# Kernel optimization log

Hardware: AMD Instinct MI355X
Metric: run time of the kernel (lower is better)

## Reference

```python
"""One inference step (DEPTH layers) of a hybrid autoregressive decoder, serving a prompt group and a sample group with the same weights.

Layer i (pre-RMSNorm, parallel branches, Griffin/Hawk-style gated merge):
  h = rmsnorm(x)
  [q | k | v | idx_q | idx_k | idx_w | ssm_u | gate_att | gate_ssm] = h @ w_in   (one combined input projection)
  branch A: DSA-style sparse GQA attention. Lightning indexer I[t,s] = sum_h w[t,h] relu(q_idx[t,h].k_idx[s]),
            each query keeps top k = min(256, L/4) causal keys and attends over the GATHERED keys (QK-norm + partial rotary).
  branch B: S5 complex-diagonal SSM (groups of 16 channels -> one 64-dim complex state each, ZOH), associative scan, Re(C s)+D u, GELU + half-GLU.
  x += w_o( sigmoid(gate_att) * (A @ w_att_br) + sigmoid(gate_ssm) * (B @ w_ssm_br) )
  x += ConvFFN(rmsnorm(x))   (up-projection -> causal depthwise conv width 3 -> GELU gate * value -> down)
  x += sigmoid(rmsnorm(x) @ w_pg) * rmsnorm(p[i] @ w_ple)   (per-layer input embedding)

Inputs: x_prompt (BATCH, SEQ, D_MODEL); x_sample (DEC_BATCH, DEC_SEQ, D_MODEL);
  cache_k, cache_v (DEPTH, N_POOL, PAGE_SIZE, KV_HEADS, HEAD_DIM) paged; cache_idx_k (DEPTH, N_POOL, PAGE_SIZE, IDX_DIM) paged;
  state_ssm_re, state_ssm_im (DEPTH, DEC_BATCH, SSM_GROUPS, SSM_STATE); state_conv (DEPTH, DEC_BATCH, CONV_W-1, 2*D_FF);
  page_table (DEC_BATCH, N_PAGES) int32; p_prompt (DEPTH, BATCH, SEQ, 256); p_sample (DEPTH, DEC_BATCH, DEC_SEQ, 256); weights.
Output tuple:
  (y_prompt (BATCH,SEQ,D_MODEL), y_sample (DEC_BATCH,DEC_SEQ,D_MODEL),
   k_prompt (DEPTH,BATCH,SEQ,KV_HEADS,HEAD_DIM), v_prompt (same), idx_k_prompt (DEPTH,BATCH,SEQ,IDX_DIM),
   ssm_re_prompt, ssm_im_prompt (DEPTH,BATCH,SSM_GROUPS,SSM_STATE), conv_prompt (DEPTH,BATCH,CONV_W-1,2*D_FF),
   k_sample (DEPTH,DEC_BATCH,DEC_SEQ,KV_HEADS,HEAD_DIM), v_sample (same), idx_k_sample (DEPTH,DEC_BATCH,DEC_SEQ,IDX_DIM),
   ssm_re_sample, ssm_im_sample (DEPTH,DEC_BATCH,SSM_GROUPS,SSM_STATE), conv_sample (DEPTH,DEC_BATCH,CONV_W-1,2*D_FF))
"""
import functools
import jax, jax.numpy as jnp
from jax import lax
import numpy as np

D_MODEL = 2048
BATCH = 16
SEQ = 2048
DEPTH = 1
DEC_BATCH = 32
DEC_SEQ = 4
PAST_LEN = 16384
PAGE_SIZE = 128

ATT_HEADS = 8
KV_HEADS = 2
HEAD_DIM = 128
GROUP = ATT_HEADS // KV_HEADS
ROT_DIM = HEAD_DIM // 4
ROPE_THETA = 500000.0
IDX_HEADS = 16
IDX_DIM = 64
IDX_ROT_DIM = IDX_DIM // 4
IDX_SCALE = (IDX_HEADS ** -0.5) * (IDX_DIM ** -0.5)
TOPK_MAX = 256
Q_BLOCK = 128
SSM_WIDTH = 512
SSM_GROUP = 16
SSM_GROUPS = SSM_WIDTH // SSM_GROUP
SSM_STATE = 64
D_FF = 5504
CONV_W = 3
PLE_DIM = 256
EPS = 1e-6

ATT_Q_W = ATT_HEADS * HEAD_DIM
ATT_KV_W = KV_HEADS * HEAD_DIM
IDX_Q_W = IDX_HEADS * IDX_DIM
IN_SIZES = (ATT_Q_W, ATT_KV_W, ATT_KV_W, IDX_Q_W, IDX_DIM, IDX_HEADS, SSM_WIDTH, D_MODEL, D_MODEL)
IN_SPLITS = tuple(int(s) for s in np.cumsum(IN_SIZES)[:-1])
IN_WIDTH = int(sum(IN_SIZES))


F32 = jnp.float32


def rmsnorm(x, g):
    xf = x.astype(F32)
    y = xf * lax.rsqrt(jnp.mean(xf * xf, axis=-1, keepdims=True) + EPS)
    return (y * g.astype(F32)).astype(x.dtype)


def partial_rope(x, pos, rot_dim):
    half = rot_dim // 2
    inv_freq = ROPE_THETA ** (-jnp.arange(half, dtype=F32) / half)
    ang = pos.astype(F32)[:, None] * inv_freq[None, :]
    cos = jnp.cos(ang)[:, None, :]
    sin = jnp.sin(ang)[:, None, :]
    xr = x[..., :rot_dim].astype(F32)
    x1, x2 = xr[..., :half], xr[..., half:]
    rot = jnp.concatenate([x1 * cos - x2 * sin, x2 * cos + x1 * sin], axis=-1).astype(x.dtype)
    return jnp.concatenate([rot, x[..., rot_dim:]], axis=-1)


def indexer_scores(iq, iw, ik):
    qk = jnp.einsum('bthd,bsd->bths', iq, ik, preferred_element_type=F32)
    return jnp.einsum('bth,bths->bts', iw.astype(F32), jax.nn.relu(qk))


def sparse_attend(q, k_sel, v_sel, valid):
    B, T = q.shape[0], q.shape[1]
    qg = q.reshape(B, T, KV_HEADS, GROUP, HEAD_DIM)
    s = jnp.einsum('btgrd,btkgd->btgrk', qg, k_sel, preferred_element_type=F32) * (HEAD_DIM ** -0.5)
    s = jnp.where(valid[:, :, None, None, :], s, -jnp.inf)
    p = jax.nn.softmax(s, axis=-1)
    o = jnp.einsum('btgrk,btkgd->btgrd', p.astype(v_sel.dtype), v_sel)
    return o.reshape(B, T, ATT_Q_W)


def gather_rows(src, idx):
    return jax.vmap(lambda s, i: s[i])(src, idx)


def prompt_sparse_attention(q, k, v, iq, ik, iw):
    B, T = q.shape[0], q.shape[1]
    topk = min(TOPK_MAX, T // 4)
    n_blk = T // Q_BLOCK
    key_pos = jnp.arange(T)

    def block(i):
        t0 = i * Q_BLOCK
        qb = lax.dynamic_slice_in_dim(q, t0, Q_BLOCK, axis=1)
        iqb = lax.dynamic_slice_in_dim(iq, t0, Q_BLOCK, axis=1)
        iwb = lax.dynamic_slice_in_dim(iw, t0, Q_BLOCK, axis=1)
        qpos = t0 + jnp.arange(Q_BLOCK)
        sc = indexer_scores(iqb, iwb, ik)
        sc = jnp.where((key_pos[None, :] <= qpos[:, None])[None], sc, -jnp.inf)
        _, idx = lax.top_k(sc, topk)
        valid = idx <= qpos[None, :, None]
        return sparse_attend(qb, gather_rows(k, idx), gather_rows(v, idx), valid)

    out = lax.map(block, jnp.arange(n_blk))
    return jnp.transpose(out, (1, 0, 2, 3)).reshape(B, T, ATT_Q_W)


def sample_sparse_attention(q, k, v, iq, ik, iw, cache_k, cache_v, cache_ik, page_table):
    B, T = q.shape[0], q.shape[1]
    past = page_table.shape[1] * PAGE_SIZE
    L = past + T
    topk = min(TOPK_MAX, L // 4)
    ik_past = cache_ik[page_table].reshape(B, past, IDX_DIM)
    ik_all = jnp.concatenate([ik_past, ik.astype(ik_past.dtype)], axis=1)
    qpos = past + jnp.arange(T)
    key_pos = jnp.arange(L)
    sc = indexer_scores(iq, iw, ik_all)
    sc = jnp.where((key_pos[None, :] <= qpos[:, None])[None], sc, -jnp.inf)
    _, idx = lax.top_k(sc, topk)
    valid = idx <= qpos[None, :, None]
    in_past = idx < past
    pidx = jnp.minimum(idx, past - 1)
    phys = jnp.take_along_axis(page_table, (pidx // PAGE_SIZE).reshape(B, -1), axis=1).reshape(pidx.shape)
    rows = phys * PAGE_SIZE + pidx % PAGE_SIZE
    flat_k = cache_k.reshape(-1, KV_HEADS, HEAD_DIM)
    flat_v = cache_v.reshape(-1, KV_HEADS, HEAD_DIM)
    nidx = jnp.clip(idx - past, 0, T - 1)
    sel = in_past[..., None, None]
    k_sel = jnp.where(sel, flat_k[rows], gather_rows(k, nidx).astype(flat_k.dtype))
    v_sel = jnp.where(sel, flat_v[rows], gather_rows(v, nidx).astype(flat_v.dtype))
    return sparse_attend(q.astype(k_sel.dtype), k_sel, v_sel, valid).astype(q.dtype)


def complex_affine_combine(e1, e2):
    a1r, a1i, b1r, b1i = e1
    a2r, a2i, b2r, b2i = e2
    ar = a2r * a1r - a2i * a1i
    ai = a2r * a1i + a2i * a1r
    br = a2r * b1r - a2i * b1i + b2r
    bi = a2r * b1i + a2i * b1r + b2i
    return (ar, ai, br, bi)


def s5_branch(u, s0_re, s0_im, lw):
    B, T = u.shape[0], u.shape[1]
    ug = u.reshape(B, T, SSM_GROUPS, SSM_GROUP).astype(F32)
    a_re = lw['ssm_a_re'].astype(F32)
    a_im = lw['ssm_a_im'].astype(F32)
    dt = jnp.exp(lw['ssm_log_dt'].astype(F32))[:, None]
    mag = jnp.exp(a_re * dt)
    ang = a_im * dt
    ab_re, ab_im = mag * jnp.cos(ang), mag * jnp.sin(ang)
    den = a_re * a_re + a_im * a_im
    f_re = ((ab_re - 1.0) * a_re + ab_im * a_im) / den
    f_im = (ab_im * a_re - (ab_re - 1.0) * a_im) / den
    b_re = lw['ssm_b_re'].astype(F32)
    b_im = lw['ssm_b_im'].astype(F32)
    bb_re = f_re[..., None] * b_re - f_im[..., None] * b_im
    bb_im = f_re[..., None] * b_im + f_im[..., None] * b_re
    bu_re = jnp.einsum('btgc,gnc->btgn', ug, bb_re)
    bu_im = jnp.einsum('btgc,gnc->btgn', ug, bb_im)
    a_seq_re = jnp.broadcast_to(ab_re[None, None], (1, T, SSM_GROUPS, SSM_STATE))
    a_seq_im = jnp.broadcast_to(ab_im[None, None], (1, T, SSM_GROUPS, SSM_STATE))
    acum_re, acum_im, s_re, s_im = lax.associative_scan(
        complex_affine_combine, (a_seq_re, a_seq_im, bu_re, bu_im), axis=1)
    x0r = s0_re.astype(F32)[:, None]
    x0i = s0_im.astype(F32)[:, None]
    s_re = s_re + acum_re * x0r - acum_im * x0i
    s_im = s_im + acum_re * x0i + acum_im * x0r
    y = (jnp.einsum('btgn,gcn->btgc', s_re, lw['ssm_c_re'].astype(F32))
         - jnp.einsum('btgn,gcn->btgc', s_im, lw['ssm_c_im'].astype(F32))
         + ug * lw['ssm_d'].astype(F32).reshape(SSM_GROUPS, SSM_GROUP))
    y = y.reshape(B, T, SSM_WIDTH).astype(u.dtype)
    z = jax.nn.gelu(y, approximate=True)
    z = z * jax.nn.sigmoid(z @ lw['w_glu'])
    return z, s_re[:, -1], s_im[:, -1]


def conv_ffn(h, conv0, lw):
    T = h.shape[1]
    up = h @ lw['w_up']
    ext = jnp.concatenate([conv0.astype(up.dtype), up], axis=1)
    cw = lw['conv_w']
    c = sum(ext[:, j:j + T] * cw[j] for j in range(CONV_W)) + lw['conv_b']
    gate, val = jnp.split(c, 2, axis=-1)
    out = (jax.nn.gelu(gate, approximate=True) * val) @ lw['w_down']
    return out, ext[:, -(CONV_W - 1):]


def decoder_layer(x, p, pos, attend, s0_re, s0_im, conv0, lw):
    B, T, _ = x.shape
    h = rmsnorm(x, lw['g_mix'])
    proj = h @ lw['w_in']
    q, k, v, iq, ik, iw, u, ga, gs = jnp.split(proj, IN_SPLITS, axis=-1)
    q = partial_rope(rmsnorm(q.reshape(B, T, ATT_HEADS, HEAD_DIM), lw['g_q']), pos, ROT_DIM)
    k = partial_rope(rmsnorm(k.reshape(B, T, KV_HEADS, HEAD_DIM), lw['g_k']), pos, ROT_DIM)
    v = v.reshape(B, T, KV_HEADS, HEAD_DIM)
    iq = partial_rope(iq.reshape(B, T, IDX_HEADS, IDX_DIM), pos, IDX_ROT_DIM)
    ik = partial_rope(ik.reshape(B, T, 1, IDX_DIM), pos, IDX_ROT_DIM).reshape(B, T, IDX_DIM)
    iw = iw * IDX_SCALE
    o_att = attend(q, k, v, iq, ik, iw)
    z, s_re, s_im = s5_branch(u, s0_re, s0_im, lw)
    merged = (jax.nn.sigmoid(ga) * (o_att @ lw['w_att_br'])
              + jax.nn.sigmoid(gs) * (z @ lw['w_ssm_br']))
    x = x + merged @ lw['w_o']
    f, conv_new = conv_ffn(rmsnorm(x, lw['g_ffn']), conv0, lw)
    x = x + f
    ple = rmsnorm(p @ lw['w_ple'], lw['g_ple'])
    x = x + jax.nn.sigmoid(rmsnorm(x, lw['g_pg']) @ lw['w_pg']) * ple
    return x, k, v, ik, s_re, s_im, conv_new


def setup_inputs(seed: int = 0) -> dict:
    key = jax.random.key(seed)
    ks = iter(jax.random.split(key, 48))

    def nrm(shape, scale):
        return jax.random.normal(next(ks), shape, F32) * scale

    n_pages = PAST_LEN // PAGE_SIZE
    n_pool = (DEC_BATCH * n_pages * 5) // 4
    page_table = jax.random.permutation(next(ks), n_pool)[:DEC_BATCH * n_pages]
    page_table = page_table.reshape(DEC_BATCH, n_pages).astype(jnp.int32)
    log_dt = jax.random.uniform(next(ks), (DEPTH, SSM_GROUPS), F32, float(np.log(1e-3)), float(np.log(1e-1)))
    a_im = jnp.pi * jnp.arange(SSM_STATE, dtype=F32)[None, None, :] + nrm((DEPTH, SSM_GROUPS, SSM_STATE), 0.01)
    return {
        'x_prompt': nrm((BATCH, SEQ, D_MODEL), 1.0),
        'x_sample': nrm((DEC_BATCH, DEC_SEQ, D_MODEL), 1.0),
        'cache_k': nrm((DEPTH, n_pool, PAGE_SIZE, KV_HEADS, HEAD_DIM), 1.0),
        'cache_v': nrm((DEPTH, n_pool, PAGE_SIZE, KV_HEADS, HEAD_DIM), 1.0),
        'cache_idx_k': nrm((DEPTH, n_pool, PAGE_SIZE, IDX_DIM), 1.0),
        'state_ssm_re': nrm((DEPTH, DEC_BATCH, SSM_GROUPS, SSM_STATE), 0.1),
        'state_ssm_im': nrm((DEPTH, DEC_BATCH, SSM_GROUPS, SSM_STATE), 0.1),
        'state_conv': nrm((DEPTH, DEC_BATCH, CONV_W - 1, 2 * D_FF), 0.5),
        'page_table': page_table,
        'p_prompt': nrm((DEPTH, BATCH, SEQ, PLE_DIM), 1.0),
        'p_sample': nrm((DEPTH, DEC_BATCH, DEC_SEQ, PLE_DIM), 1.0),
        'g_mix': 1.0 + nrm((DEPTH, D_MODEL), 0.05),
        'w_in': nrm((DEPTH, D_MODEL, IN_WIDTH), D_MODEL ** -0.5),
        'g_q': 1.0 + nrm((DEPTH, HEAD_DIM), 0.05),
        'g_k': 1.0 + nrm((DEPTH, HEAD_DIM), 0.05),
        'ssm_a_re': -0.5 + nrm((DEPTH, SSM_GROUPS, SSM_STATE), 0.01),
        'ssm_a_im': a_im,
        'ssm_log_dt': log_dt,
        'ssm_b_re': nrm((DEPTH, SSM_GROUPS, SSM_STATE, SSM_GROUP), (2 * SSM_GROUP) ** -0.5),
        'ssm_b_im': nrm((DEPTH, SSM_GROUPS, SSM_STATE, SSM_GROUP), (2 * SSM_GROUP) ** -0.5),
        'ssm_c_re': nrm((DEPTH, SSM_GROUPS, SSM_GROUP, SSM_STATE), (2 * SSM_STATE) ** -0.5),
        'ssm_c_im': nrm((DEPTH, SSM_GROUPS, SSM_GROUP, SSM_STATE), (2 * SSM_STATE) ** -0.5),
        'ssm_d': nrm((DEPTH, SSM_WIDTH), 1.0),
        'w_glu': nrm((DEPTH, SSM_WIDTH, SSM_WIDTH), SSM_WIDTH ** -0.5),
        'w_att_br': nrm((DEPTH, ATT_Q_W, D_MODEL), ATT_Q_W ** -0.5),
        'w_ssm_br': nrm((DEPTH, SSM_WIDTH, D_MODEL), SSM_WIDTH ** -0.5),
        'w_o': nrm((DEPTH, D_MODEL, D_MODEL), D_MODEL ** -0.5),
        'g_ffn': 1.0 + nrm((DEPTH, D_MODEL), 0.05),
        'w_up': nrm((DEPTH, D_MODEL, 2 * D_FF), D_MODEL ** -0.5),
        'conv_w': nrm((DEPTH, CONV_W, 2 * D_FF), CONV_W ** -0.5),
        'conv_b': nrm((DEPTH, 2 * D_FF), 0.02),
        'w_down': nrm((DEPTH, D_FF, D_MODEL), D_FF ** -0.5),
        'w_ple': nrm((DEPTH, PLE_DIM, D_MODEL), PLE_DIM ** -0.5),
        'g_ple': 1.0 + nrm((DEPTH, D_MODEL), 0.05),
        'g_pg': 1.0 + nrm((DEPTH, D_MODEL), 0.05),
        'w_pg': nrm((DEPTH, D_MODEL, D_MODEL), D_MODEL ** -0.5),
    }


def reference(x_prompt, x_sample, cache_k, cache_v, cache_idx_k, state_ssm_re, state_ssm_im, state_conv,
              page_table, p_prompt, p_sample, g_mix, w_in, g_q, g_k, ssm_a_re, ssm_a_im, ssm_log_dt,
              ssm_b_re, ssm_b_im, ssm_c_re, ssm_c_im, ssm_d, w_glu, w_att_br, w_ssm_br, w_o, g_ffn,
              w_up, conv_w, conv_b, w_down, w_ple, g_ple, g_pg, w_pg):
    Bp, Tp = x_prompt.shape[0], x_prompt.shape[1]
    Ts = x_sample.shape[1]
    past = page_table.shape[1] * PAGE_SIZE
    pos_prompt = jnp.arange(Tp)
    pos_sample = past + jnp.arange(Ts)
    xp, xs = x_prompt, x_sample
    kp, vp, ikp, srp, sip, cvp = [], [], [], [], [], []
    ks_, vs_, iks, srs, sis, cvs = [], [], [], [], [], []
    for i in range(DEPTH):
        lw = dict(g_mix=g_mix[i], w_in=w_in[i], g_q=g_q[i], g_k=g_k[i],
                  ssm_a_re=ssm_a_re[i], ssm_a_im=ssm_a_im[i], ssm_log_dt=ssm_log_dt[i],
                  ssm_b_re=ssm_b_re[i], ssm_b_im=ssm_b_im[i], ssm_c_re=ssm_c_re[i], ssm_c_im=ssm_c_im[i],
                  ssm_d=ssm_d[i], w_glu=w_glu[i], w_att_br=w_att_br[i], w_ssm_br=w_ssm_br[i], w_o=w_o[i],
                  g_ffn=g_ffn[i], w_up=w_up[i], conv_w=conv_w[i], conv_b=conv_b[i], w_down=w_down[i],
                  w_ple=w_ple[i], g_ple=g_ple[i], g_pg=g_pg[i], w_pg=w_pg[i])
        zs = jnp.zeros((Bp, SSM_GROUPS, SSM_STATE), F32)
        zc = jnp.zeros((Bp, CONV_W - 1, 2 * D_FF), xp.dtype)
        xp, k1, v1, ik1, sr1, si1, cv1 = decoder_layer(
            xp, p_prompt[i], pos_prompt, prompt_sparse_attention, zs, zs, zc, lw)
        kp.append(k1); vp.append(v1); ikp.append(ik1); srp.append(sr1); sip.append(si1); cvp.append(cv1)
        attend_s = functools.partial(sample_sparse_attention, cache_k=cache_k[i], cache_v=cache_v[i],
                                     cache_ik=cache_idx_k[i], page_table=page_table)
        xs, k2, v2, ik2, sr2, si2, cv2 = decoder_layer(
            xs, p_sample[i], pos_sample, attend_s, state_ssm_re[i], state_ssm_im[i], state_conv[i], lw)
        ks_.append(k2); vs_.append(v2); iks.append(ik2); srs.append(sr2); sis.append(si2); cvs.append(cv2)
    return (xp, xs,
            jnp.stack(kp, 0), jnp.stack(vp, 0), jnp.stack(ikp, 0),
            jnp.stack(srp, 0), jnp.stack(sip, 0), jnp.stack(cvp, 0),
            jnp.stack(ks_, 0), jnp.stack(vs_, 0), jnp.stack(iks, 0),
            jnp.stack(srs, 0), jnp.stack(sis, 0), jnp.stack(cvs, 0))
```

## Files before the change

### kernel.hip

```cpp
#include <hip/hip_runtime.h>
#include <cstdio>
#include <cstdint>

#define LAS __attribute__((address_space(3)))
#define GAS __attribute__((address_space(1)))
typedef unsigned short bf16_t;
typedef short bf16x8 __attribute__((ext_vector_type(8)));
typedef short bf16x4 __attribute__((ext_vector_type(4)));
typedef float f32x4 __attribute__((ext_vector_type(4)));
typedef float f32x2 __attribute__((ext_vector_type(2)));
typedef float f32x16 __attribute__((ext_vector_type(16)));
typedef unsigned u32x4 __attribute__((ext_vector_type(4)));
typedef unsigned u32x2 __attribute__((ext_vector_type(2)));
typedef unsigned long long u64;

constexpr int DM = 2048, NB = 16, SEQ = 2048, DB = 32, DT = 4, PAST = 16384, PAGE = 128, NPG = 128;
constexpr int TP = NB * SEQ, TS = DB * DT, MR = TP + TS, MP = 33024;
constexpr int NH = 8, NKV = 2, HD = 128, IH = 16, IDD = 64;
constexpr int SSMW = 512, SG = 32, SN = 64;
constexpr int DFF = 5504, DFF2 = 11008, PLE = 256;
constexpr int INW = 7248, INWP = 7424;
constexpr int C_Q = 0, C_K = 1024, C_V = 1280, C_IQ = 1536, C_IK = 2560, C_IW = 2624, C_U = 2640, C_GA = 3152, C_GS = 5200;
constexpr float EPS = 1e-6f, IDX_SCALE = 0.03125f;
constexpr int SSM_L = 32, SSM_NCH = SEQ / SSM_L;
constexpr int SLEN = PAST + DT, SSTR = 16400;

constexpr size_t O_Y = 0;
constexpr size_t O_KP = (size_t)MR * DM;
constexpr size_t O_VP = O_KP + (size_t)TP * 256;
constexpr size_t O_IKP = O_VP + (size_t)TP * 256;
constexpr size_t O_SRP = O_IKP + (size_t)TP * 64;
constexpr size_t O_SIP = O_SRP + (size_t)NB * SG * SN;
constexpr size_t O_CVP = O_SIP + (size_t)NB * SG * SN;
constexpr size_t O_KS = O_CVP + (size_t)NB * 2 * DFF2;
constexpr size_t O_VS = O_KS + (size_t)TS * 256;
constexpr size_t O_IKS = O_VS + (size_t)TS * 256;
constexpr size_t O_SRS = O_IKS + (size_t)TS * 64;
constexpr size_t O_SIS = O_SRS + (size_t)DB * SG * SN;
constexpr size_t O_CVS = O_SIS + (size_t)DB * SG * SN;
constexpr size_t O_END = O_CVS + (size_t)DB * 2 * DFF2;
static_assert(O_END == 87572480, "output size");

constexpr size_t MiB = 1u << 20;
constexpr size_t al(size_t x) { return (x + MiB - 1) & ~(MiB - 1); }
constexpr size_t WS_CTL = 0, CTL_ZERO_BYTES = MiB;
constexpr size_t WS_RT = WS_CTL + MiB;
constexpr size_t WS_SSC = WS_RT + MiB;
constexpr size_t WS_WIN = WS_SSC + MiB;
constexpr size_t WS_WGLU = WS_WIN + al((size_t)INWP * DM * 2);
constexpr size_t WS_WATT = WS_WGLU + al((size_t)512 * 512 * 2);
constexpr size_t WS_WSSM = WS_WATT + al((size_t)DM * 1024 * 2);
constexpr size_t WS_WO = WS_WSSM + al((size_t)DM * 512 * 2);
constexpr size_t WS_WUP = WS_WO + al((size_t)DM * DM * 2);
constexpr size_t WS_WDN = WS_WUP + al((size_t)DFF2 * DM * 2);
constexpr size_t WS_WPLE = WS_WDN + al((size_t)DM * DFF * 2);
constexpr size_t WS_WPG = WS_WPLE + al((size_t)DM * PLE * 2);
constexpr size_t WS_H = WS_WPG + al((size_t)DM * DM * 2);
constexpr size_t WS_PBF = WS_H + al((size_t)MP * DM * 2);
constexpr size_t WS_PLER = WS_PBF + al((size_t)MP * PLE * 2);
constexpr size_t WS_RSP = WS_PLER + al((size_t)MP * DM * 2);
constexpr size_t WS_A0 = WS_RSP + MiB;
constexpr size_t WS_PROJ = WS_A0;
constexpr size_t WS_QN = WS_PROJ + al((size_t)MP * INWP * 2);
constexpr size_t WS_KN = WS_QN + al((size_t)MP * 1024 * 2);
constexpr size_t WS_VB = WS_KN + al((size_t)MP * 256 * 2);
constexpr size_t WS_IQ = WS_VB + al((size_t)MP * 256 * 2);
constexpr size_t WS_IKR = WS_IQ + al((size_t)MP * 1024 * 2);
constexpr size_t WS_IW = WS_IKR + al((size_t)MP * 64 * 2);
constexpr size_t WS_SC = WS_IW + al((size_t)MP * 16 * 4);
constexpr size_t WS_SSC2 = WS_SC + al((size_t)NB * SEQ * SEQ * 4);
constexpr size_t WS_BM = WS_SSC2 + al((size_t)TS * SSTR * 4);
constexpr size_t WS_SIDX = WS_BM + al((size_t)TP * 32 * 8);
constexpr size_t WS_OATT = WS_SIDX + MiB;
constexpr size_t WS_Z = WS_OATT + al((size_t)MP * 1024 * 2);
constexpr size_t WS_Z2 = WS_Z + al((size_t)MP * 512 * 2);
constexpr size_t WS_SE = WS_Z2 + al((size_t)MP * 512 * 2);
constexpr size_t WS_SIN = WS_SE + al((size_t)NB * SSM_NCH * SG * SN * 8);
constexpr size_t WS_MRG = WS_SIN + al((size_t)NB * SSM_NCH * SG * SN * 8);
constexpr size_t WS_A_END = WS_MRG + al((size_t)MP * DM * 2);
constexpr size_t WS_UP = WS_A0;
constexpr size_t WS_ACT = WS_UP + al((size_t)MP * DFF2 * 2);
constexpr size_t WS_B_END = WS_ACT + al((size_t)MP * DFF * 2);
constexpr size_t WS_END = WS_A_END > WS_B_END ? WS_A_END : WS_B_END;
static_assert(WS_END < (size_t)2600 * MiB, "d_ws map too large");
constexpr size_t SSC_ABAR = 0, SSC_A32 = 16384, SSC_BBT = 32768, SSC_CMT = 32768 + 131072, SSC_END = SSC_CMT + 131072;
static_assert(SSC_END <= MiB, "ssc");
constexpr int CW_BAR = 4096;

constexpr int RING_BYTES = 131072;
constexpr int LDSCTL_OFF = RING_BYTES, MISC_OFF = LDSCTL_OFF + 320;
constexpr int LDS_BYTES = 147456;
constexpr int NWAVES = 8;

__device__ __forceinline__ unsigned cvt_pk_bf16(float lo, float hi) { unsigned r; asm volatile("v_cvt_pk_bf16_f32 %0, %1, %2" : "=v"(r) : "v"(lo), "v"(hi)); return r; }
__device__ __forceinline__ float bf_lo(unsigned w) { return __uint_as_float(w << 16); }
__device__ __forceinline__ float bf_hi(unsigned w) { return __uint_as_float(w & 0xffff0000u); }
__device__ __forceinline__ float bf2f(bf16_t x) { return __uint_as_float(((unsigned)x) << 16); }
__device__ __forceinline__ float sigmoidf_(float x) { return __builtin_amdgcn_rcpf(1.0f + __expf(-x)); }
__device__ __forceinline__ float gelu_tanh(float y) { const float t = 1.5957691216057308f * (y + 0.044715f * y * y * y); return y * __builtin_amdgcn_rcpf(1.0f + __expf(-t)); }
__device__ __forceinline__ float wave_sum(float v) {
#pragma unroll
    for (int o = 1; o < 64; o <<= 1) v += __shfl_xor(v, o);
    return v;
}
#define LDS_WAIT() asm volatile("s_waitcnt lgkmcnt(0)" ::: "memory")
#define VM_WAIT() asm volatile("s_waitcnt vmcnt(0)" ::: "memory")
namespace pg8 {
#define PG8_LAS __attribute__((address_space(3)))
constexpr int BM = 256, BK = 64, HALF = 128, HTB = HALF * BK * 2  , STAGE_BYTES = 8 * HTB, NXCD = 8, WGM = 8;

__host__ __device__ __forceinline__ int lds_byte(int r, int c) { const int st = (r >> 4) * 2 + (c >> 5), rr = r & 15, cc = c & 31, ob = rr * 64 + cc * 2; return st * 1024 + (ob ^ (((ob >> 9) & 1) << 5)); }
__host__ __device__ __forceinline__ void stage_rc(int b, int& R, int& C) { const int st = b / 1024, sb = b % 1024, swz = sb ^ (((sb >> 9) & 1) << 5); R = (st >> 1) * 16 + swz / 64; C = (st & 1) * 32 + (swz % 64) / 2; }
__host__ __device__ __forceinline__ int perm32(int rho) { const int n = rho >> 4, i = rho & 15; return 8 * (i >> 2) + 4 * n + (i & 3); }

struct Unit { int pm, pn; };
struct Gemm { const bf16_t* A; const bf16_t* Bt; int M, N, K, lda; };

struct StaticOrder {
    int nM, nN, nwg, G, c;
    __host__ __device__ void init(int M, int N, int G_, int c_) { nM = M / BM; nN = N / BM; nwg = nM * nN; G = G_; c = c_; }
    __host__ __device__ bool next(int i, Unit& u) const {
        const long L = (long)i * G + c; if (L >= nwg) return false;
        int wgid = (int)L; { const int q = nwg / NXCD, r = nwg % NXCD, xcd = wgid % NXCD, off = wgid / NXCD; wgid = (xcd < r ? xcd * (q + 1) : r * (q + 1) + (xcd - r) * q) + off; }
        const int nig = WGM * nN, gid = wgid / nig, fm = gid * WGM, gsz = (nM - fm) < WGM ? (nM - fm) : WGM;
        u.pm = fm + ((wgid % nig) % gsz); u.pn = (wgid % nig) / gsz; return true;
    }
    __device__ __forceinline__ void a_ready(const Unit&) const {}
    __device__ __forceinline__ void done(const Unit&) const {}
};
template <class Epi, class Sched, bool ALIGN_EPI = false, bool SP2 = false>
__device__ __forceinline__ void gemm_phase(PG8_LAS unsigned char* lds, const Gemm g, const Sched& S, const Epi& E) {
    const int tid = threadIdx.x, wid = __builtin_amdgcn_readfirstlane(tid >> 6), lane = tid & 63, wr = wid >> 2, wc = wid & 3, fr = lane & 15, fq = lane >> 4;
    const int K = g.K, nt = K / BK;
    unsigned voffA[2], voffB[2];
#pragma unroll
    for (int i = 0; i < 2; ++i) { int R, C; stage_rc(tid * 16 + i * 8192, R, C); const int Rb = Epi::PERM ? ((R & ~31) + perm32(R & 31)) : R;
        voffA[i] = (unsigned)(R * g.lda + C) * 2u; voffB[i] = (unsigned)(Rb * K + C) * 2u; }
    const size_t kstep = (size_t)(BK * 2);
    const size_t hstepB = (size_t)HALF * K * 2, hstepA = (size_t)HALF * g.lda * 2;
    const size_t tstepB = 2 * hstepB, tstepA = 2 * hstepA;
    const unsigned ldsw = (unsigned)wid * 1024u;
    const int aoff = lds_byte(wr * 64 + fr, fq * 8), boff = lds_byte(wc * 32 + fr, fq * 8);
#define PG8_SA(b, h) (((b) * 2 + (h)) * HTB)
#define PG8_SB(b, h) ((4 + (b) * 2 + (h)) * HTB)
#define PG8_STAGE(bufoff, gbase, voff) do { _Pragma("unroll") for (int _i = 0; _i < 2; ++_i) \
        __builtin_amdgcn_global_load_lds((const unsigned*)((const char*)(gbase) + (voff)[_i]), (PG8_LAS unsigned*)(lds + (bufoff) + ldsw + _i * 8192), 16, 0, 0); } while (0)
#define PG8_LDA(dst, b, h) do { _Pragma("unroll") for (int m = 0; m < 4; ++m) _Pragma("unroll") for (int k = 0; k < 2; ++k) dst[m][k] = *(const PG8_LAS bf16x8*)(lds + PG8_SA(b, h) + aoff + m * 2048 + k * 1024); } while (0)
#define PG8_LDB(dst, b, h) do { _Pragma("unroll") for (int n = 0; n < 2; ++n) _Pragma("unroll") for (int k = 0; k < 2; ++k) dst[n][k] = *(const PG8_LAS bf16x8*)(lds + PG8_SB(b, h) + boff + n * 2048 + k * 1024); } while (0)
#define PG8_MMA(ai, bj, At, Bt) do { __builtin_amdgcn_s_setprio(1); _Pragma("unroll") for (int m = 0; m < 4; ++m) _Pragma("unroll") for (int n = 0; n < 2; ++n) _Pragma("unroll") for (int k = 0; k < 2; ++k) \
        acc[ai][bj][m][n] = __builtin_amdgcn_mfma_f32_16x16x32_bf16(Bt[n][k], At[m][k], acc[ai][bj][m][n], 0, 0, 0); __builtin_amdgcn_s_setprio(0); } while (0)
#define PG8_WAIT_V(n) asm volatile("s_waitcnt vmcnt(" #n ")" ::: "memory")
#define PG8_WAIT_L(n) asm volatile("s_waitcnt lgkmcnt(" #n ")" ::: "memory")
#define PG8_BAR __builtin_amdgcn_s_barrier()
#define PG8_SCHED __builtin_amdgcn_sched_barrier(0)
    Unit cur, nxt; int ui = 0;
    if (!S.next(0, cur)) return;
    f32x4 acc[2][2][4][2];
#pragma unroll
    for (int a = 0; a < 2; ++a)
#pragma unroll
        for (int b = 0; b < 2; ++b)
#pragma unroll
            for (int m = 0; m < 4; ++m)
#pragma unroll
                for (int n = 0; n < 2; ++n) acc[a][b][m][n] = (f32x4){0.f, 0.f, 0.f, 0.f};
    bf16x8 At[4][2], B0[2][2], B1[2][2];
    const char* cA = (const char*)g.A + (size_t)cur.pm * tstepA; const char* cB = (const char*)g.Bt + (size_t)cur.pn * tstepB;
    S.a_ready(cur);
    if constexpr (SP2) {
        PG8_STAGE(PG8_SB(0, 0), cB, voffB); PG8_STAGE(PG8_SB(0, 1), cB + hstepB, voffB); PG8_STAGE(PG8_SA(0, 0), cA, voffA); PG8_STAGE(PG8_SA(0, 1), cA + hstepA, voffA);
        if (wr == 1) PG8_BAR;
        PG8_WAIT_V(2); PG8_BAR;
        PG8_STAGE(PG8_SB(1, 0), cB + kstep, voffB); PG8_STAGE(PG8_SA(1, 0), cA + kstep, voffA); PG8_STAGE(PG8_SB(1, 1), cB + hstepB + kstep, voffB);
        PG8_WAIT_V(6); PG8_BAR;
    } else {
        PG8_STAGE(PG8_SB(0, 0), cB, voffB); PG8_STAGE(PG8_SA(0, 0), cA, voffA); PG8_STAGE(PG8_SB(0, 1), cB + hstepB, voffB); PG8_STAGE(PG8_SA(0, 1), cA + hstepA, voffA);
        if (wr == 1) PG8_BAR;
        PG8_WAIT_V(4); PG8_BAR;
        PG8_STAGE(PG8_SB(1, 0), cB + kstep, voffB); PG8_STAGE(PG8_SA(1, 0), cA + kstep, voffA); PG8_STAGE(PG8_SB(1, 1), cB + hstepB + kstep, voffB);
        PG8_WAIT_V(6); PG8_BAR;
    }
    for (;;) {
        const bool has_next = S.next(ui + 1, nxt);
        const char* nA = has_next ? (const char*)g.A + (size_t)nxt.pm * tstepA : cA; const char* nB = has_next ? (const char*)g.Bt + (size_t)nxt.pn * tstepB : cB;
        for (int t = 0; t < nt; t += 2) {
            const bool last = (t == nt - 2);
            const char* a1 = cA + (size_t)(t + 1) * kstep;
            const char* a2 = last ? nA : cA + (size_t)(t + 2) * kstep; const char* b2 = last ? nB : cB + (size_t)(t + 2) * kstep;
            const char* a3 = a2 + kstep; const char* b3 = b2 + kstep;
            if (last && has_next) S.a_ready(nxt);
            if constexpr (SP2) {
            PG8_LDB(B0, 0, 0); PG8_LDB(B1, 0, 1); PG8_SCHED; PG8_LDA(At, 0, 0); PG8_STAGE(PG8_SA(1, 1), a1 + hstepA, voffA);
            PG8_WAIT_V(8); PG8_WAIT_L(0); PG8_BAR; PG8_MMA(0, 0, At, B0); PG8_MMA(0, 1, At, B1); PG8_BAR; PG8_SCHED;
            PG8_LDA(At, 0, 1); PG8_STAGE(PG8_SB(0, 0), b2, voffB); PG8_STAGE(PG8_SB(0, 1), b2 + hstepB, voffB); PG8_STAGE(PG8_SA(0, 0), a2, voffA);
            PG8_WAIT_V(8); PG8_WAIT_L(0); PG8_BAR; PG8_MMA(1, 0, At, B0); PG8_MMA(1, 1, At, B1); PG8_BAR; PG8_SCHED;
            PG8_LDB(B0, 1, 0); PG8_LDB(B1, 1, 1); PG8_SCHED; PG8_LDA(At, 1, 0); PG8_STAGE(PG8_SA(0, 1), a2 + hstepA, voffA);
            PG8_WAIT_V(8); PG8_WAIT_L(0); PG8_BAR; PG8_MMA(0, 0, At, B0); PG8_MMA(0, 1, At, B1); PG8_BAR; PG8_SCHED;
            PG8_LDA(At, 1, 1); PG8_STAGE(PG8_SB(1, 0), b3, voffB); PG8_STAGE(PG8_SB(1, 1), b3 + hstepB, voffB); PG8_STAGE(PG8_SA(1, 0), a3, voffA);
            PG8_WAIT_V(8); PG8_WAIT_L(0); PG8_BAR; PG8_MMA(1, 0, At, B0); PG8_MMA(1, 1, At, B1); PG8_BAR; PG8_SCHED;
            } else {
            PG8_LDB(B0, 0, 0); PG8_SCHED; PG8_LDA(At, 0, 0); PG8_STAGE(PG8_SA(1, 1), a1 + hstepA, voffA);
            PG8_WAIT_L(8); PG8_BAR; PG8_WAIT_L(0); PG8_MMA(0, 0, At, B0); PG8_BAR; PG8_SCHED;
            PG8_LDB(B1, 0, 1); PG8_STAGE(PG8_SB(0, 0), b2, voffB);
            PG8_BAR; PG8_WAIT_L(0); PG8_MMA(0, 1, At, B1); PG8_BAR;
            PG8_LDA(At, 0, 1); PG8_STAGE(PG8_SA(0, 0), a2, voffA);
            PG8_BAR; PG8_WAIT_L(0); PG8_MMA(1, 0, At, B0); PG8_BAR; PG8_SCHED;
            PG8_STAGE(PG8_SB(0, 1), b2 + hstepB, voffB);
            PG8_WAIT_V(6); PG8_BAR; PG8_MMA(1, 1, At, B1); PG8_BAR;
            PG8_LDB(B0, 1, 0); PG8_SCHED; PG8_LDA(At, 1, 0); PG8_STAGE(PG8_SA(0, 1), a2 + hstepA, voffA);
            PG8_WAIT_L(8); PG8_BAR; PG8_WAIT_L(0); PG8_MMA(0, 0, At, B0); PG8_BAR; PG8_SCHED;
            PG8_LDB(B1, 1, 1); PG8_STAGE(PG8_SB(1, 0), b3, voffB);
            PG8_BAR; PG8_WAIT_L(0); PG8_MMA(0, 1, At, B1); PG8_BAR;
            PG8_LDA(At, 1, 1); PG8_STAGE(PG8_SA(1, 0), a3, voffA);
            PG8_BAR; PG8_WAIT_L(0); PG8_MMA(1, 0, At, B0); PG8_BAR; PG8_SCHED;
            PG8_STAGE(PG8_SB(1, 1), b3 + hstepB, voffB);
            PG8_WAIT_V(6); PG8_BAR; PG8_MMA(1, 1, At, B1); PG8_BAR;
            }
        }
        if constexpr (ALIGN_EPI) { if (wr == 0) PG8_BAR; }
        if constexpr (!Epi::AFTER_DRAIN) { E(acc, cur, wr, wc, fr, fq); S.done(cur); }
        if (!has_next) break;
#pragma unroll
        for (int a = 0; a < 2; ++a)
#pragma unroll
            for (int b = 0; b < 2; ++b)
#pragma unroll
                for (int m = 0; m < 4; ++m)
#pragma unroll
                    for (int n = 0; n < 2; ++n) acc[a][b][m][n] = (f32x4){0.f, 0.f, 0.f, 0.f};
        cur = nxt; cA = nA; cB = nB; ++ui;
        if constexpr (ALIGN_EPI) { if (wr == 1) PG8_BAR; }
    }
    PG8_WAIT_V(0);
    if constexpr (!ALIGN_EPI) { if (wr == 0) PG8_BAR; }
    PG8_BAR;
    if constexpr (Epi::AFTER_DRAIN) { E.fused(acc, cur, wr, wc, fr, fq, lds, wid, lane); S.done(cur); }
#undef PG8_SA
#undef PG8_SB
#undef PG8_STAGE
#undef PG8_LDA
#undef PG8_LDB
#undef PG8_MMA
#undef PG8_WAIT_V
#undef PG8_WAIT_L
#undef PG8_BAR
#undef PG8_SCHED
}
}
#define EPI_ROWS_BEGIN  _Pragma("unroll") for (int ai = 0; ai < 2; ++ai) _Pragma("unroll") for (int m = 0; m < 4; ++m) { const int row = u.pm * 256 + ai * 128 + wr * 64 + m * 16 + fr;
#define EPI_ROWS_END    }
__device__ __forceinline__ u32x4 pack8(const f32x4 a, const f32x4 b) { u32x4 w; w.x = cvt_pk_bf16(a[0], a[1]); w.y = cvt_pk_bf16(a[2], a[3]); w.z = cvt_pk_bf16(b[0], b[1]); w.w = cvt_pk_bf16(b[2], b[3]); return w; }
__device__ __forceinline__ void unpack8(const u32x4 w, f32x4& a, f32x4& b) { a = (f32x4){bf_lo(w.x), bf_hi(w.x), bf_lo(w.y), bf_hi(w.y)}; b = (f32x4){bf_lo(w.z), bf_hi(w.z), bf_lo(w.w), bf_hi(w.w)}; }
__device__ __forceinline__ f32x4 sig4(const f32x4 x) { return (f32x4){sigmoidf_(x[0]), sigmoidf_(x[1]), sigmoidf_(x[2]), sigmoidf_(x[3])}; }

__device__ __forceinline__ void ssq_add(float* ssq, int row, float part, int fq) { part += __shfl_xor(part, 16); part += __shfl_xor(part, 32); if (fq == 0) atomicAdd(ssq + row, part); }
__device__ __forceinline__ float sq4(const f32x4 a) { return (a[0] * a[0] + a[1] * a[1]) + (a[2] * a[2] + a[3] * a[3]); }
template <int RS, bool SSQ> struct EpiStoreBf16 {
    static constexpr bool PERM = true, AFTER_DRAIN = false;
    bf16_t* O; int ldc; const float* rs; float* ssq;
    __device__ __forceinline__ void operator()(const f32x4 (&acc)[2][2][4][2], const pg8::Unit& u, int wr, int wc, int fr, int fq) const {
        const int col0 = u.pn * 256 + wc * 32 + 8 * fq;
        EPI_ROWS_BEGIN
            bf16_t* rowp = O + (size_t)row * ldc + col0;
            float sc = 1.f; if (RS == 1) sc = rs[row]; if (RS == 2) sc = 1.0f / sqrtf(rs[row] * (1.f / DM) + EPS);
            float part = 0.f;
#pragma unroll
            for (int bj = 0; bj < 2; ++bj) { const f32x4 v0 = acc[ai][bj][m][0] * sc, v1 = acc[ai][bj][m][1] * sc; if (SSQ) part += sq4(v0) + sq4(v1); *(u32x4*)(rowp + bj * 128) = pack8(v0, v1); }
            if (SSQ) ssq_add(ssq, row, part, fq);
        EPI_ROWS_END
    }
};
struct EpiGlu {
    static constexpr bool PERM = true, AFTER_DRAIN = false;
    const bf16_t* Z; bf16_t* O; int ldc;
    __device__ __forceinline__ void operator()(const f32x4 (&acc)[2][2][4][2], const pg8::Unit& u, int wr, int wc, int fr, int fq) const {
        const int col0 = u.pn * 256 + wc * 32 + 8 * fq;
        EPI_ROWS_BEGIN
#pragma unroll
            for (int bj = 0; bj < 2; ++bj) { const size_t o = (size_t)row * ldc + col0 + bj * 128; f32x4 z0, z1; unpack8(*(const u32x4*)(Z + o), z0, z1);
                *(u32x4*)(O + o) = pack8(z0 * sig4(acc[ai][bj][m][0]), z1 * sig4(acc[ai][bj][m][1])); }
        EPI_ROWS_END
    }
};
template <bool ADD> struct EpiGate {
    static constexpr bool PERM = true, AFTER_DRAIN = false;
    const bf16_t* Gt; int ldg; bf16_t* O; int ldc;
    __device__ __forceinline__ void operator()(const f32x4 (&acc)[2][2][4][2], const pg8::Unit& u, int wr, int wc, int fr, int fq) const {
        const int col0 = u.pn * 256 + wc * 32 + 8 * fq;
        EPI_ROWS_BEGIN
#pragma unroll
            for (int bj = 0; bj < 2; ++bj) { f32x4 g0, g1; unpack8(*(const u32x4*)(Gt + (size_t)row * ldg + col0 + bj * 128), g0, g1);
                f32x4 r0 = sig4(g0) * acc[ai][bj][m][0], r1 = sig4(g1) * acc[ai][bj][m][1]; bf16_t* op = O + (size_t)row * ldc + col0 + bj * 128;
                if (ADD) { f32x4 o0, o1; unpack8(*(const u32x4*)op, o0, o1); r0 += o0; r1 += o1; }
                *(u32x4*)op = pack8(r0, r1); }
        EPI_ROWS_END
    }
};
struct EpiResidBf {
    static constexpr bool PERM = true, AFTER_DRAIN = false;
    bf16_t* X; float* ssq;
    __device__ __forceinline__ void operator()(const f32x4 (&acc)[2][2][4][2], const pg8::Unit& u, int wr, int wc, int fr, int fq) const {
        const int col0 = u.pn * 256 + wc * 32 + 8 * fq;
        EPI_ROWS_BEGIN
            bf16_t* rowp = X + (size_t)row * DM + col0; float part = 0.f;
#pragma unroll
            for (int bj = 0; bj < 2; ++bj) { f32x4 x0, x1; unpack8(*(const u32x4*)(rowp + bj * 128), x0, x1); x0 += acc[ai][bj][m][0]; x1 += acc[ai][bj][m][1]; part += sq4(x0) + sq4(x1); *(u32x4*)(rowp + bj * 128) = pack8(x0, x1); }
            ssq_add(ssq, row, part, fq);
        EPI_ROWS_END
    }
};
struct EpiPg {
    static constexpr bool PERM = false, AFTER_DRAIN = false;
    float* out; const bf16_t* x2; const bf16_t* pr; const float* ssq2; const float* ssqp; const float* gp;
    __device__ __forceinline__ void operator()(const f32x4 (&acc)[2][2][4][2], const pg8::Unit& u, int wr, int wc, int fr, int fq) const {
        const int col0 = u.pn * 256 + wc * 32 + 4 * fq;
        f32x4 gv[2][2];
#pragma unroll
        for (int bj = 0; bj < 2; ++bj)
#pragma unroll
            for (int n = 0; n < 2; ++n) gv[bj][n] = *(const f32x4*)(gp + col0 + bj * 128 + n * 16);
        EPI_ROWS_BEGIN
            if (row < MR) { const float r2 = 1.0f / sqrtf(ssq2[row] * (1.f / DM) + EPS), rp = 1.0f / sqrtf(ssqp[row] * (1.f / DM) + EPS);
                float* o = out + (size_t)row * DM + col0; const bf16_t* p = pr + (size_t)row * DM + col0; const bf16_t* xx = x2 + (size_t)row * DM + col0;
#pragma unroll
                for (int bj = 0; bj < 2; ++bj)
#pragma unroll
                    for (int n = 0; n < 2; ++n) { const u32x2 w = *(const u32x2*)(p + bj * 128 + n * 16); const f32x4 pv = (f32x4){bf_lo(w.x), bf_hi(w.x), bf_lo(w.y), bf_hi(w.y)};
                        const u32x2 xw = *(const u32x2*)(xx + bj * 128 + n * 16); const f32x4 xv = (f32x4){bf_lo(xw.x), bf_hi(xw.x), bf_lo(xw.y), bf_hi(xw.y)};
                        *(f32x4*)(o + bj * 128 + n * 16) = xv + sig4(acc[ai][bj][m][n] * r2) * pv * gv[bj][n] * rp; } }
        EPI_ROWS_END
    }
};
#define XB_TMO      128
#define XB_XCNT(j)  (256  + 64 * (j))
#define XB_XSUB(j)  (1280 + 64 * (j))
#define XB_XGEN(j)  (2304 + 64 * (j))
#define XB_TOP      3328
#define XB_TOPGEN   3392
#define XCD_BAR_WORDS 3456
#define XB_SPIN_CAP (1u << 18)

__device__ __forceinline__ unsigned xb_ld(unsigned* p)              { return __hip_atomic_load(p, __ATOMIC_RELAXED, __HIP_MEMORY_SCOPE_AGENT); }
__device__ __forceinline__ unsigned xb_add(unsigned* p, unsigned v) { return __hip_atomic_fetch_add(p, v, __ATOMIC_RELAXED, __HIP_MEMORY_SCOPE_AGENT); }
__device__ __forceinline__ unsigned xb_xcc_id() { return (unsigned)__builtin_amdgcn_s_getreg((3 << 11) | 20) & 0xFu; }
#define XB_SPIN(cond, bar) do { unsigned _sp = 0; while (cond) { __builtin_amdgcn_s_sleep(1); \
    if ((++_sp & 255u) == 0u) { if (xb_ld(&(bar)[XB_TMO])) break; if (_sp > XB_SPIN_CAP) { atomicAdd(&(bar)[XB_TMO], 1u); break; } } } } while (0)

struct XcdBarrier {
    unsigned* bar; unsigned x;
    volatile LAS unsigned* st;
};

__device__ __forceinline__ XcdBarrier xcd_barrier_post(unsigned* bar, volatile LAS unsigned* st) {
    XcdBarrier b; b.bar = bar; b.x = xb_xcc_id(); b.st = st;
    if (threadIdx.x == 0) (void)xb_add(&bar[XB_XCNT(b.x)], 1u);
    return b;
}
__device__ __forceinline__ void xcd_barrier_complete(unsigned* bar, unsigned x, unsigned& nloc, unsigned& nx) {
    const unsigned G = gridDim.x * gridDim.y * gridDim.z;
    unsigned sum, cnt, mine, sp = 0u;
    for (;;) {
        sum = 0u; cnt = 0u; mine = 0u;
#pragma unroll
        for (unsigned j = 0; j < 16; ++j) { const unsigned c = xb_ld(&bar[XB_XCNT(j)]); sum += c; cnt += (c > 0u) ? 1u : 0u; mine = (j == x) ? c : mine; }
        if (sum == G) break;
        __builtin_amdgcn_s_sleep(1);
        if ((++sp & 255u) == 0u) { if (xb_ld(&bar[XB_TMO])) break; if (sp > XB_SPIN_CAP) { atomicAdd(&bar[XB_TMO], 1u); break; } }
    }
    nloc = mine > 0u ? mine : 1u; nx = cnt > 0u ? cnt : 1u;
}

__device__ __forceinline__ void xcd_barrier(const XcdBarrier& b) {
    asm volatile("s_waitcnt vmcnt(0)" ::: "memory");
    __syncthreads();
    if (threadIdx.x == 0) {
        unsigned* bar = b.bar;
        __builtin_amdgcn_s_waitcnt(0);
        unsigned nloc = b.st[0], nx = b.st[1];
        if (nloc == 0u) { xcd_barrier_complete(bar, b.x, nloc, nx); b.st[0] = nloc; b.st[1] = nx; }
        const unsigned old = xb_add(&bar[XB_XSUB(b.x)], 1u);
        const unsigned gen = old / nloc;
        if (old + 1u == (gen + 1u) * nloc) {
            __builtin_amdgcn_fence(__ATOMIC_RELEASE, "agent");
            asm volatile("s_waitcnt vmcnt(0)" ::: "memory");
            const unsigned og = xb_add(&bar[XB_TOP], 1u);
            const unsigned tg = og / nx;
            if (og + 1u == (tg + 1u) * nx) xb_add(&bar[XB_TOPGEN], 1u);
            else XB_SPIN(xb_ld(&bar[XB_TOPGEN]) == tg, bar);
            __builtin_amdgcn_fence(__ATOMIC_ACQUIRE, "agent");
            xb_add(&bar[XB_XGEN(b.x)], 1u);
            asm volatile("s_waitcnt vmcnt(0)" ::: "memory");
        } else {
            XB_SPIN(xb_ld(&bar[XB_XGEN(b.x)]) == gen, bar);
            __builtin_amdgcn_fence(__ATOMIC_ACQUIRE, "agent");
            asm volatile("s_waitcnt vmcnt(0)" ::: "memory");
        }
    }
    __syncthreads();
}
__device__ __forceinline__ void cexp_d(double re, double im, int k, double& ore, double& oim) {
    const double sc = 1.0 / (double)(1ull << k); const double zr = re * sc, zi = im * sc;
    double tr = 1.0, ti = 0.0, sr = 1.0, si = 0.0;
#pragma unroll 1
    for (int n = 1; n <= 12; ++n) { const double inv = 1.0 / (double)n; const double nr = (tr * zr - ti * zi) * inv, ni = (tr * zi + ti * zr) * inv; tr = nr; ti = ni; sr += tr; si += ti; }
#pragma unroll 1
    for (int i = 0; i < k; ++i) { const double nr = sr * sr - si * si, ni = 2.0 * sr * si; sr = nr; si = ni; }
    ore = sr; oim = si;
}

__device__ __forceinline__ void transpose_item(const float* __restrict__ W, int K, int N, bf16_t* __restrict__ WT, int nblk, LAS float* scr, int item, int lane, const float* __restrict__ gk = nullptr) {
    const int kb = item / nblk, nb = item % nblk, k0 = 64 * kb, n0 = 32 * nb;
    const int nn = n0 + (lane & 31); const bool ok = nn < N;
#pragma unroll 8
    for (int i = 0; i < 32; ++i) { const int kk = 2 * i + (lane >> 5); float w = ok ? W[(size_t)(k0 + kk) * N + nn] : 0.f; if (gk) w *= gk[k0 + kk]; scr[kk * 33 + (lane & 31)] = w; }
    LDS_WAIT(); asm volatile("" ::: "memory");
    const int c = lane & 7;
#pragma unroll
    for (int j = 0; j < 4; ++j) { const int n = (lane >> 3) + 8 * j; const LAS float* s = scr + (8 * c) * 33 + n;
        u32x4 o; o.x = cvt_pk_bf16(s[0 * 33], s[1 * 33]); o.y = cvt_pk_bf16(s[2 * 33], s[3 * 33]); o.z = cvt_pk_bf16(s[4 * 33], s[5 * 33]); o.w = cvt_pk_bf16(s[6 * 33], s[7 * 33]);
        *(u32x4*)(WT + (size_t)(n0 + n) * K + k0 + 8 * c) = o; }
    LDS_WAIT(); asm volatile("" ::: "memory");
}
__device__ __forceinline__ void row_to_bf16_rstd(const float* __restrict__ xrow, bf16_t* __restrict__ orow, float* __restrict__ rs, int lane) {
    const f32x4* xr = (const f32x4*)xrow + lane;
    f32x4 v[8]; float s = 0.f;
#pragma unroll
    for (int j = 0; j < 8; ++j) { v[j] = xr[64 * j]; s += (v[j].x * v[j].x + v[j].y * v[j].y) + (v[j].z * v[j].z + v[j].w * v[j].w); }
    s = wave_sum(s);
    u32x2* o8 = (u32x2*)orow + lane;
#pragma unroll
    for (int j = 0; j < 8; ++j) { u32x2 w; w.x = cvt_pk_bf16(v[j].x, v[j].y); w.y = cvt_pk_bf16(v[j].z, v[j].w); o8[64 * j] = w; }
    if (lane == 0) *rs = 1.0f / sqrtf(s * (1.f / DM) + EPS);
}
__device__ __forceinline__ void ld16bf(const bf16_t* p, float (&v)[16]) {
    const u32x4 a = *(const u32x4*)p, b = *(const u32x4*)(p + 8);
    v[0] = bf_lo(a.x); v[1] = bf_hi(a.x); v[2] = bf_lo(a.y); v[3] = bf_hi(a.y); v[4] = bf_lo(a.z); v[5] = bf_hi(a.z); v[6] = bf_lo(a.w); v[7] = bf_hi(a.w);
    v[8] = bf_lo(b.x); v[9] = bf_hi(b.x); v[10] = bf_lo(b.y); v[11] = bf_hi(b.y); v[12] = bf_lo(b.z); v[13] = bf_hi(b.z); v[14] = bf_lo(b.w); v[15] = bf_hi(b.w);
}
__device__ __forceinline__ void st16bf(bf16_t* p, const float (&v)[16]) {
    u32x4 a, b; a.x = cvt_pk_bf16(v[0], v[1]); a.y = cvt_pk_bf16(v[2], v[3]); a.z = cvt_pk_bf16(v[4], v[5]); a.w = cvt_pk_bf16(v[6], v[7]);
    b.x = cvt_pk_bf16(v[8], v[9]); b.y = cvt_pk_bf16(v[10], v[11]); b.z = cvt_pk_bf16(v[12], v[13]); b.w = cvt_pk_bf16(v[14], v[15]);
    *(u32x4*)p = a; *(u32x4*)(p + 8) = b;
}
__device__ __forceinline__ void st16f(float* p, const float (&v)[16]) {
#pragma unroll
    for (int j = 0; j < 4; ++j) *(f32x4*)(p + 4 * j) = (f32x4){v[4 * j], v[4 * j + 1], v[4 * j + 2], v[4 * j + 3]};
}
__device__ __forceinline__ void norm_rope128(float (&v)[16], int sub, const float* __restrict__ g, const float* __restrict__ rt) {
    float ss = 0.f;
#pragma unroll
    for (int e = 0; e < 16; ++e) ss += v[e] * v[e];
    ss += __shfl_xor(ss, 1); ss += __shfl_xor(ss, 2); ss += __shfl_xor(ss, 4);
    const float rstd = 1.0f / sqrtf(ss * (1.f / 128.f) + EPS);
#pragma unroll
    for (int e = 0; e < 16; ++e) v[e] = v[e] * rstd * g[sub * 16 + e];
#pragma unroll
    for (int e = 0; e < 16; ++e) { const float o = __shfl_xor(v[e], 1); const float c = rt[e], s = rt[16 + e];
        const float r0 = v[e] * c - o * s, r1 = v[e] * c + o * s;
        v[e] = sub == 0 ? r0 : (sub == 1 ? r1 : v[e]); }
}
__device__ __forceinline__ void rope64(float (&v)[16], const float* __restrict__ rt) {
#pragma unroll
    for (int i = 0; i < 8; ++i) { const float c = rt[32 + i], s = rt[40 + i]; const float x1 = v[i], x2 = v[8 + i]; v[i] = x1 * c - x2 * s; v[8 + i] = x2 * c + x1 * s; }
}
__device__ __forceinline__ void ta_row(int row, int lane, const bf16_t* __restrict__ proj, const float* __restrict__ RT, const float* __restrict__ gq, const float* __restrict__ gk,
                                       bf16_t* __restrict__ qn, bf16_t* __restrict__ kn, bf16_t* __restrict__ vb, bf16_t* __restrict__ iqr, bf16_t* __restrict__ ikr, float* __restrict__ iws, float* __restrict__ out) {
    const bf16_t* pr = proj + (size_t)row * INWP;
    const int pi = row < TP ? (row & (SEQ - 1)) : SEQ + ((row - TP) & 3);
    const float* rt = RT + pi * 48;
    const bool isp = row < TP; const int rs = isp ? row : row - TP;
    float v[16];
    ld16bf(pr + C_Q + 16 * lane, v); norm_rope128(v, lane & 7, gq, rt); st16bf(qn + (size_t)row * 1024 + 16 * lane, v);
    { const int l = lane & 15; ld16bf(pr + C_K + 16 * l, v); norm_rope128(v, l & 7, gk, rt);
      if (lane < 16) { st16bf(kn + (size_t)row * 256 + 16 * l, v); st16f(out + (isp ? O_KP : O_KS) + (size_t)rs * 256 + 16 * l, v); } }
    if (lane < 16) { ld16bf(pr + C_V + 16 * lane, v); *(u32x4*)(vb + (size_t)row * 256 + 16 * lane) = *(const u32x4*)(pr + C_V + 16 * lane); *(u32x4*)(vb + (size_t)row * 256 + 16 * lane + 8) = *(const u32x4*)(pr + C_V + 16 * lane + 8);
      st16f(out + (isp ? O_VP : O_VS) + (size_t)rs * 256 + 16 * lane, v); }
    ld16bf(pr + C_IQ + 16 * lane, v); if ((lane & 3) == 0) rope64(v, rt); st16bf(iqr + (size_t)row * 1024 + 16 * lane, v);
    if (lane < 4) { ld16bf(pr + C_IK + 16 * lane, v); if (lane == 0) rope64(v, rt); st16bf(ikr + (size_t)row * 64 + 16 * lane, v); st16f(out + (isp ? O_IKP : O_IKS) + (size_t)rs * 64 + 16 * lane, v); }
    if (lane < 16) iws[(size_t)row * 16 + lane] = bf2f(pr[C_IW + lane]) * IDX_SCALE;
}
__device__ __forceinline__ bf16x8 as_bf16x8(const u32x4 w) { return __builtin_bit_cast(bf16x8, w); }
__device__ __forceinline__ void idx_load_a(const bf16_t* __restrict__ iqr, size_t row0, int lane, bf16x8 (&a)[4]) {
    const int rho = lane & 31, h = lane >> 5; const int tok = (rho >> 2) & 1, head = (rho & 3) + 4 * (rho >> 3);
    const bf16_t* p = iqr + (row0 + tok) * 1024 + head * 64 + 8 * h;
#pragma unroll
    for (int kk = 0; kk < 4; ++kk) a[kk] = *(const bf16x8*)(p + 16 * kk);
}
__device__ __forceinline__ float idx_reduce(const f32x16& acc, const f32x4 (&wv)[4]) {
    float s = 0.f;
#pragma unroll
    for (int r = 0; r < 16; ++r) s += wv[r >> 2][r & 3] * fmaxf(acc[r], 0.f);
    return s;
}
__device__ __forceinline__ void idx_prompt_block(int b, int qb, int wave, int lane, const bf16_t* __restrict__ iqr, const bf16_t* __restrict__ ikr, const float* __restrict__ iws, float* __restrict__ sc) {
    const int h = lane >> 5, kl = lane & 31;
    bf16x8 a[4][4]; f32x4 wv[4][4]; size_t rowi[4];
#pragma unroll
    for (int i = 0; i < 4; ++i) { const size_t row0 = (size_t)b * SEQ + 64 * qb + 2 * (4 * wave + i); rowi[i] = row0 + h; idx_load_a(iqr, row0, lane, a[i]);
#pragma unroll
        for (int j = 0; j < 4; ++j) wv[i][j] = *(const f32x4*)(iws + (row0 + h) * 16 + 4 * j); }
    const int ntile = 2 * qb + 2;
    const bf16_t* kp = ikr + ((size_t)b * SEQ + kl) * 64 + 8 * h;
    bf16x8 bc[4], bn[4];
#pragma unroll
    for (int kk = 0; kk < 4; ++kk) bc[kk] = *(const bf16x8*)(kp + 16 * kk);
    for (int kt = 0; kt < ntile; ++kt) {
        if (kt + 1 < ntile) {
#pragma unroll
            for (int kk = 0; kk < 4; ++kk) bn[kk] = *(const bf16x8*)(kp + (size_t)(kt + 1) * 32 * 64 + 16 * kk); }
#pragma unroll
        for (int i = 0; i < 4; ++i) { f32x16 acc = {};
#pragma unroll
            for (int kk = 0; kk < 4; ++kk) acc = __builtin_amdgcn_mfma_f32_32x32x16_bf16(a[i][kk], bc[kk], acc, 0, 0, 0);
            sc[rowi[i] * SEQ + 32 * kt + kl] = idx_reduce(acc, wv[i]); }
#pragma unroll
        for (int kk = 0; kk < 4; ++kk) bc[kk] = bn[kk];
    }
}
__device__ __forceinline__ void idx_sample_unit(int b, int c, int wave, int lane, const bf16_t* __restrict__ iqr, const bf16_t* __restrict__ ikr, const float* __restrict__ iws,
                                                const float* __restrict__ cik, const int* __restrict__ pt, float* __restrict__ ssc) {
    const int h = lane >> 5, kl = lane & 31;
    bf16x8 a[2][4]; f32x4 wv[2][4];
#pragma unroll
    for (int i = 0; i < 2; ++i) { const size_t row0 = (size_t)TP + 4 * b + 2 * i; idx_load_a(iqr, row0, lane, a[i]);
#pragma unroll
        for (int j = 0; j < 4; ++j) wv[i][j] = *(const f32x4*)(iws + (row0 + h) * 16 + 4 * j); }
    const int pgl = 8 * c + wave; const int page = pt[b * NPG + pgl];
#pragma unroll 1
    for (int kt = 0; kt < 4; ++kt) {
        const float* p = cik + ((size_t)page * PAGE + 32 * kt + kl) * 64 + 8 * h; bf16x8 bc[4];
#pragma unroll
        for (int kk = 0; kk < 4; ++kk) { const f32x4 x0 = *(const f32x4*)(p + 16 * kk), x1 = *(const f32x4*)(p + 16 * kk + 4); bc[kk] = as_bf16x8(pack8(x0, x1)); }
#pragma unroll
        for (int i = 0; i < 2; ++i) { f32x16 acc = {};
#pragma unroll
            for (int kk = 0; kk < 4; ++kk) acc = __builtin_amdgcn_mfma_f32_32x32x16_bf16(a[i][kk], bc[kk], acc, 0, 0, 0);
            ssc[(size_t)(b * 4 + 2 * i + h) * SSTR + pgl * PAGE + 32 * kt + kl] = idx_reduce(acc, wv[i]); }
    }
    if (c == 15 && wave == 0) {
        const bf16_t* p = ikr + ((size_t)TP + 4 * b + (kl & 3)) * 64 + 8 * h; bf16x8 bc[4];
#pragma unroll
        for (int kk = 0; kk < 4; ++kk) bc[kk] = *(const bf16x8*)(p + 16 * kk);
#pragma unroll
        for (int i = 0; i < 2; ++i) { f32x16 acc = {};
#pragma unroll
            for (int kk = 0; kk < 4; ++kk) acc = __builtin_amdgcn_mfma_f32_32x32x16_bf16(a[i][kk], bc[kk], acc, 0, 0, 0);
            const float s = idx_reduce(acc, wv[i]); if (kl < 4) ssc[(size_t)(b * 4 + 2 * i + h) * SSTR + PAST + kl] = s; }
    }
}
__device__ __forceinline__ unsigned fkey(float v) { const unsigned u = __float_as_uint(v); return (u >> 31) ? ~u : (u | 0x80000000u); }
__device__ __forceinline__ void select_prompt_row(int row, int lane, const float* __restrict__ sc, u64* __restrict__ bm) {
    const int t = row & (SEQ - 1);
    u64 myword = 0ull;
    if (t < 256) {
        const int n = t + 1 - 64 * lane; myword = n >= 64 ? ~0ull : (n > 0 ? ((1ull << n) - 1ull) : 0ull);
    } else {
        unsigned key[32]; const int nreg = (t >> 6) + 1; const float* sr = sc + (size_t)row * SEQ;
#pragma unroll
        for (int j = 0; j < 32; ++j) { key[j] = 0u; if (j < nreg) { const int s = 64 * j + lane; if (s <= t) key[j] = fkey(sr[s]); } }
        unsigned T = 0u;
#pragma unroll 1
        for (int bit = 31; bit >= 0; --bit) {
            const unsigned cand = T | (1u << bit); int cnt = 0;
#pragma unroll
            for (int gq = 0; gq < 4; ++gq) if (8 * gq < nreg) {
#pragma unroll
                for (int j = 8 * gq; j < 8 * gq + 8; ++j) cnt += __popcll(__ballot(key[j] >= cand)); }
            if (cnt >= 256) { T = cand; if (cnt == 256) break; }
        }
#pragma unroll
        for (int j = 0; j < 32; ++j) { const u64 w = __ballot(key[j] >= T); if (lane == j) myword = w; }
    }
    if (lane < 32) bm[(size_t)row * 32 + lane] = myword;
}
__device__ __forceinline__ void select_sample_row(int r, int tid, int lane, int wave, const float* __restrict__ ssc, int* __restrict__ sidx, LAS unsigned* red) {
    const int L = PAST + 1 + (r & 3);
    unsigned key[33]; const float* sr = ssc + (size_t)r * SSTR;
#pragma unroll
    for (int j = 0; j < 33; ++j) { const int s = j * 512 + tid; key[j] = s < L ? fkey(sr[s]) : 0u; }
    unsigned T = 0u;
#pragma unroll 1
    for (int bit = 31; bit >= 0; --bit) {
        const unsigned cand = T | (1u << bit); int c = 0;
#pragma unroll
        for (int j = 0; j < 33; ++j) c += (key[j] >= cand) ? 1 : 0;
#pragma unroll
        for (int o = 1; o < 64; o <<= 1) c += __shfl_xor(c, o);
        LAS unsigned* buf = red + (bit & 1) * 8;
        if (lane == 0) buf[wave] = (unsigned)c;
        __syncthreads();
        int tot = 0;
#pragma unroll
        for (int w = 0; w < 8; ++w) tot += (int)buf[w];
        if (tot >= 256) { T = cand; if (tot == 256) break; }
    }
    int c = 0;
#pragma unroll
    for (int j = 0; j < 33; ++j) c += (key[j] >= T) ? 1 : 0;
    int incl = c;
#pragma unroll
    for (int o = 1; o < 64; o <<= 1) { const int v = __shfl_up(incl, o); if (lane >= o) incl += v; }
    __syncthreads();
    if (lane == 63) red[16 + wave] = (unsigned)incl;
    __syncthreads();
    int base = incl - c;
#pragma unroll
    for (int w = 0; w < 8; ++w) if (w < wave) base += (int)red[16 + w];
    int* so = sidx + r * 256;
#pragma unroll
    for (int j = 0; j < 33; ++j) if (key[j] >= T) { if (base < 256) so[base] = j * 512 + tid; ++base; }
    __syncthreads();
}
struct SsmConst { const float* abar; const float* a32; const bf16_t* bbt; const bf16_t* cmt; };
template <int MODE>
__device__ __forceinline__ void ssm_task(int set, int g, int chunk, int lane, const SsmConst sc, const bf16_t* __restrict__ proj, const float* __restrict__ dvec,
                                         f32x2* __restrict__ SE, const f32x2* __restrict__ SIN, const float* __restrict__ s0re, const float* __restrict__ s0im,
                                         bf16_t* __restrict__ zb, float* __restrict__ ore, float* __restrict__ oim) {
    const int bq = lane & 15, q = lane >> 4; const int b = set * 16 + bq;
    bf16x4 bbt[8];
#pragma unroll
    for (int j = 0; j < 8; ++j) bbt[j] = *(const bf16x4*)(sc.bbt + ((size_t)(g * 128 + 16 * j + bq)) * 16 + 4 * q);
    float ar[16], ai[16], sr[16], si[16];
#pragma unroll
    for (int m = 0; m < 16; ++m) { const f32x2 a = *(const f32x2*)(sc.abar + ((size_t)(g * 64 + 16 * q + m)) * 2); ar[m] = a.x; ai[m] = a.y; sr[m] = 0.f; si[m] = 0.f; }
    bf16x8 cmt[4]; f32x4 dv = {0.f, 0.f, 0.f, 0.f};
    if (MODE != 0) {
#pragma unroll
        for (int j = 0; j < 4; ++j) cmt[j] = *(const bf16x8*)(sc.cmt + ((size_t)(g * 16 + bq)) * 128 + 32 * j + 8 * q);
        dv = *(const f32x4*)(dvec + 16 * g + 4 * q);
    }
    size_t row0; int nstep;
    if (MODE == 2) { row0 = (size_t)TP + 4 * b; nstep = DT;
#pragma unroll
        for (int m = 0; m < 16; ++m) { sr[m] = s0re[((size_t)b * SG + g) * SN + 16 * q + m]; si[m] = s0im[((size_t)b * SG + g) * SN + 16 * q + m]; } }
    else { row0 = (size_t)b * SEQ + (size_t)chunk * SSM_L; nstep = SSM_L;
        if (MODE == 1) {
#pragma unroll
            for (int m = 0; m < 16; ++m) { const f32x2 s = SIN[(((size_t)b * SSM_NCH + chunk) * SG + g) * SN + 16 * q + m]; sr[m] = s.x; si[m] = s.y; } } }
    const bf16_t* up = proj + row0 * INWP + C_U + 16 * g + 4 * q;
    bf16x4 ucur = *(const bf16x4*)up;
#pragma unroll 1
    for (int t = 0; t < nstep; ++t) {
        bf16x4 unxt = ucur; if (t + 1 < nstep) unxt = *(const bf16x4*)(up + (size_t)(t + 1) * INWP);
        f32x4 bu[8];
#pragma unroll
        for (int j = 0; j < 8; ++j) bu[j] = __builtin_amdgcn_mfma_f32_16x16x16bf16_1k(bbt[j], ucur, (f32x4){0.f, 0.f, 0.f, 0.f}, 0, 0, 0);
#pragma unroll
        for (int jh = 0; jh < 4; ++jh)
#pragma unroll
            for (int i = 0; i < 4; ++i) { const int m = 4 * jh + i; const float nr = ar[m] * sr[m] - ai[m] * si[m] + bu[2 * jh][i], ni = ar[m] * si[m] + ai[m] * sr[m] + bu[2 * jh + 1][i]; sr[m] = nr; si[m] = ni; }
        if (MODE != 0) {
            f32x4 y = {0.f, 0.f, 0.f, 0.f};
#pragma unroll
            for (int j = 0; j < 4; ++j) { u32x4 w; w.x = cvt_pk_bf16(sr[4 * j], sr[4 * j + 1]); w.y = cvt_pk_bf16(sr[4 * j + 2], sr[4 * j + 3]); w.z = cvt_pk_bf16(si[4 * j], si[4 * j + 1]); w.w = cvt_pk_bf16(si[4 * j + 2], si[4 * j + 3]);
                y = __builtin_amdgcn_mfma_f32_16x16x32_bf16(cmt[j], as_bf16x8(w), y, 0, 0, 0); }
            const u32x2 uw = __builtin_bit_cast(u32x2, ucur);
            const f32x4 uf = (f32x4){bf_lo(uw.x), bf_hi(uw.x), bf_lo(uw.y), bf_hi(uw.y)};
            y += dv * uf;
            u32x2 zo; zo.x = cvt_pk_bf16(gelu_tanh(y[0]), gelu_tanh(y[1])); zo.y = cvt_pk_bf16(gelu_tanh(y[2]), gelu_tanh(y[3]));
            *(u32x2*)(zb + (row0 + t) * SSMW + 16 * g + 4 * q) = zo;
        }
        ucur = unxt;
    }
    if (MODE == 0) {
        f32x2* e = SE + (((size_t)b * SSM_NCH + chunk) * SG + g) * SN + 16 * q;
#pragma unroll
        for (int m = 0; m < 16; ++m) e[m] = (f32x2){sr[m], si[m]};
    }
    if (MODE == 2) {
#pragma unroll
        for (int m = 0; m < 16; ++m) { ore[((size_t)b * SG + g) * SN + 16 * q + m] = sr[m]; oim[((size_t)b * SG + g) * SN + 16 * q + m] = si[m]; }
    }
}
__device__ __forceinline__ void ssm_carry(int idx  , const float* __restrict__ a32, const f32x2* __restrict__ SE, f32x2* __restrict__ SIN, float* __restrict__ ore, float* __restrict__ oim) {
    const int b = idx >> 11, gn = idx & 2047;
    const f32x2 a = *(const f32x2*)(a32 + (size_t)gn * 2);
    float sr = 0.f, si = 0.f;
#pragma unroll 4
    for (int j = 0; j < SSM_NCH; ++j) { const size_t o = ((size_t)b * SSM_NCH + j) * (SG * SN) + gn; SIN[o] = (f32x2){sr, si}; const f32x2 e = SE[o];
        const float nr = a.x * sr - a.y * si + e.x, ni = a.x * si + a.y * sr + e.y; sr = nr; si = ni; }
    ore[(size_t)b * (SG * SN) + gn] = sr; oim[(size_t)b * (SG * SN) + gn] = si;
}
__device__ __forceinline__ void ssm_constants(int gn, const float* __restrict__ a_re, const float* __restrict__ a_im, const float* __restrict__ log_dt, const float* __restrict__ b_re, const float* __restrict__ b_im,
                                              const float* __restrict__ c_re, const float* __restrict__ c_im, unsigned char* __restrict__ ssc) {
    const int g = gn >> 6, n = gn & 63;
    double dt, dum; cexp_d((double)log_dt[g], 0.0, 10, dt, dum);
    const double lr = (double)a_re[gn], li = (double)a_im[gn];
    double abr, abi; cexp_d(lr * dt, li * dt, 10, abr, abi);
    double p32r = abr, p32i = abi;
#pragma unroll 1
    for (int i = 0; i < 5; ++i) { const double nr = p32r * p32r - p32i * p32i, ni = 2.0 * p32r * p32i; p32r = nr; p32i = ni; }
    const double den = lr * lr + li * li;
    const double fr = ((abr - 1.0) * lr + abi * li) / den, fi = (abi * lr - (abr - 1.0) * li) / den;
    float* ab = (float*)(ssc + SSC_ABAR) + (size_t)gn * 2; ab[0] = (float)abr; ab[1] = (float)abi;
    float* a3 = (float*)(ssc + SSC_A32) + (size_t)gn * 2; a3[0] = (float)p32r; a3[1] = (float)p32i;
    bf16_t* bbt = (bf16_t*)(ssc + SSC_BBT); bf16_t* cmt = (bf16_t*)(ssc + SSC_CMT);
    const int qq = n >> 4, jh = (n >> 2) & 3, i = n & 3;
#pragma unroll
    for (int ri = 0; ri < 2; ++ri) {
        const int rowl = 16 * (2 * jh + ri) + 4 * qq + i;
        const int kap = 32 * jh + 8 * qq + 4 * ri + i;
#pragma unroll 1
        for (int c = 0; c < 16; ++c) {
            const double br = (double)b_re[(size_t)gn * 16 + c], bi = (double)b_im[(size_t)gn * 16 + c];
            const double v = ri == 0 ? (fr * br - fi * bi) : (fr * bi + fi * br);
            bbt[((size_t)g * 128 + rowl) * 16 + c] = (bf16_t)(cvt_pk_bf16((float)v, 0.f) & 0xffffu);
            const float cv = ri == 0 ? c_re[((size_t)g * 16 + c) * 64 + n] : -c_im[((size_t)g * 16 + c) * 64 + n];
            cmt[((size_t)g * 16 + c) * 128 + kap] = (bf16_t)(cvt_pk_bf16(cv, 0.f) & 0xffffu);
        }
    }
}
namespace att {
constexpr int D = 128, NW = 8, QBLK = 32, KVBLK = 64, QB = NW * QBLK;
constexpr int SHM_V = KVBLK * D * 2, SHM_K = KVBLK * D * 2;
constexpr int LDS_BYTES_ATT = 2 * SHM_V + 2 * SHM_K + NW * 64 * 4;
constexpr int QS = 1024, KS = 256;
constexpr float SCALE = 0.08838834764831845f, THR = 8.f;
#define KSWZ(row, colB) ((row) * 256 + ((colB) ^ (((row) & 7) << 4)))
#define SBAR() __builtin_amdgcn_sched_barrier(0)
__device__ __forceinline__ int v_st(int k, int c) { const int kk = (k & ~0xC) | ((k & 4) << 1) | ((k & 8) >> 1); return ((kk >> 3) * 4 + (c >> 5)) * 512 + ((kk & 7) * 32 + (c & 31)) * 2; }
__device__ __forceinline__ int v_rd_base(int lane) { return ((lane & 3) << 3) | (((lane >> 2) & 3) << 6) | (((lane >> 4) & 1) << 5) | (((lane >> 5) & 1) << 8); }
constexpr int v_rd_off(int d0, int ks, int half) { return d0 * 512 + ks * 4096 + half * 2048; }
__device__ __forceinline__ int crow(int r, int hi) { return (r & 3) + 8 * (r >> 2) + 4 * hi; }
__device__ __forceinline__ bf16x8 load8(const bf16_t* p) { return *reinterpret_cast<const bf16x8*>(p); }
__device__ __forceinline__ void mask_bits(f32x16& p0, f32x16& p1, u64 w, int hi) {
    const float NEG = -__builtin_inff();
    const unsigned lo = (unsigned)w >> (4 * hi), hh = (unsigned)(w >> 32) >> (4 * hi);
#pragma unroll
    for (int r = 0; r < 16; ++r) {
        const int c = (r & 3) + 8 * (r >> 2);
        if (!((lo >> c) & 1u)) p0[r] = NEG;
        if (!((hh >> c) & 1u)) p1[r] = NEG;
    }
}
__device__ __forceinline__ void partialSM(f32x16& p0, f32x16& p1, float& m_reg, float& mn, float& alpha) {
    float pmax = p0[0]; for (int r = 1; r < 16; ++r) pmax = fmaxf(pmax, p0[r]); for (int r = 0; r < 16; ++r) pmax = fmaxf(pmax, p1[r]);
    { auto rr = __builtin_amdgcn_permlane32_swap(__float_as_uint(pmax), __float_as_uint(pmax), false, false);
      pmax = fmaxf(__uint_as_float(rr[0]), __uint_as_float(rr[1])); }
    constexpr float C2 = 1.4426950408889634f * SCALE;
    if (__builtin_expect(__all((pmax - m_reg) * SCALE <= THR), 1)) { mn = m_reg; alpha = 1.f; }
    else { mn = fmaxf(m_reg, pmax); alpha = __builtin_amdgcn_exp2f((m_reg - mn) * C2); m_reg = mn; }
    const float mnL = -mn * C2;
    for (int r = 0; r < 16; ++r) p0[r] = fmaf(p0[r], C2, mnL); for (int r = 0; r < 16; ++r) p1[r] = fmaf(p1[r], C2, mnL);
    for (int r = 0; r < 16; ++r) p0[r] = __builtin_amdgcn_exp2f(p0[r]);
}
__device__ __forceinline__ void finishSM(f32x16& p0, f32x16& p1, float alpha, float& l_reg, bf16x8& pa0, bf16x8& pa1, bf16x8& pa2, bf16x8& pa3) {
    for (int r = 0; r < 16; ++r) p1[r] = __builtin_amdgcn_exp2f(p1[r]);
    float ps = 0; for (int r = 0; r < 16; ++r) ps += p0[r]; for (int r = 0; r < 16; ++r) ps += p1[r];
    { auto rr = __builtin_amdgcn_permlane32_swap(__float_as_uint(ps), __float_as_uint(ps), false, false);
      ps = __uint_as_float(rr[0]) + __uint_as_float(rr[1]); }
    l_reg = l_reg * alpha + ps;
#define PK4(P, B_, OUT) do { unsigned a0 = cvt_pk_bf16(P[B_+0], P[B_+1]), a1 = cvt_pk_bf16(P[B_+2], P[B_+3]);                          \
        unsigned b0 = cvt_pk_bf16(P[B_+4], P[B_+5]), b1 = cvt_pk_bf16(P[B_+6], P[B_+7]);                                             \
        auto r0 = __builtin_amdgcn_permlane32_swap(a0, b0, false, false); auto r1 = __builtin_amdgcn_permlane32_swap(a1, b1, false, false); \
        u32x4 w = {r0[0], r1[0], r0[1], r1[1]}; OUT = *reinterpret_cast<bf16x8*>(&w); } while (0)
    PK4(p0, 0, pa0); PK4(p0, 8, pa1); PK4(p1, 0, pa2); PK4(p1, 8, pa3);
#undef PK4
}
template <int KB>
__device__ __forceinline__ void qkt(f32x16& p0, f32x16& p1, const char* K_lds, int r32, int hi, const bf16x8* qr) {
    p0 = f32x16{}; p1 = f32x16{};
    const char* kb[4];
#pragma unroll
    for (int dd = 0; dd < 4; ++dd) kb[dd] = K_lds + KB * SHM_K + KSWZ(r32, (dd * 16 + hi * 8) * 2);
#pragma unroll
    for (int d0 = 0; d0 < 8; ++d0) { const char* a = kb[d0 & 3] + (d0 >> 2) * 128;
        bf16x8 b0 = *reinterpret_cast<const bf16x8*>(a);
        bf16x8 b1 = *reinterpret_cast<const bf16x8*>(a + 32 * 256);
        p0 = __builtin_amdgcn_mfma_f32_32x32x16_bf16(b0, qr[d0], p0, 0, 0, 0);
        p1 = __builtin_amdgcn_mfma_f32_32x32x16_bf16(b1, qr[d0], p1, 0, 0, 0); }
}
typedef short s16x4 __attribute__((ext_vector_type(4)));
template <int VB>
__device__ __forceinline__ void pv_tile(f32x16* o, int vb0, bf16x8 pa0, bf16x8 pa1, bf16x8 pa2, bf16x8 pa3) {
#define TRRD(dst, off) asm volatile("ds_read_b64_tr_b16 %0, %1 offset:%2" : "=&v"(dst) : "v"(vb0), "i"(off) : "memory")
#define PV_D0(d0) do { s16x4 l0, l1, l2, l3, h0, h1, h2, h3; constexpr int b_ = VB * SHM_V + v_rd_off(d0, 0, 0); \
        TRRD(l0, b_); TRRD(h0, b_ + 2048); TRRD(l1, b_ + 4096); TRRD(h1, b_ + 6144); TRRD(l2, b_ + 8192); TRRD(h2, b_ + 10240); TRRD(l3, b_ + 12288); TRRD(h3, b_ + 14336); \
        asm volatile("s_waitcnt lgkmcnt(0)" ::: "memory"); SBAR();   \
        o[d0] = __builtin_amdgcn_mfma_f32_32x32x16_bf16(pa0, (bf16x8){l0[0], l0[1], l0[2], l0[3], h0[0], h0[1], h0[2], h0[3]}, o[d0], 0, 0, 0);   \
        o[d0] = __builtin_amdgcn_mfma_f32_32x32x16_bf16(pa1, (bf16x8){l1[0], l1[1], l1[2], l1[3], h1[0], h1[1], h1[2], h1[3]}, o[d0], 0, 0, 0);   \
        o[d0] = __builtin_amdgcn_mfma_f32_32x32x16_bf16(pa2, (bf16x8){l2[0], l2[1], l2[2], l2[3], h2[0], h2[1], h2[2], h2[3]}, o[d0], 0, 0, 0);   \
        o[d0] = __builtin_amdgcn_mfma_f32_32x32x16_bf16(pa3, (bf16x8){l3[0], l3[1], l3[2], l3[3], h3[0], h3[1], h3[2], h3[3]}, o[d0], 0, 0, 0); } while (0)
    PV_D0(0); PV_D0(1); PV_D0(2); PV_D0(3);
#undef PV_D0
#undef TRRD
}
struct BlockRef { const bf16_t* Q; const bf16_t* K; const bf16_t* V; bf16_t* O; const u64* MB; int P0; };
struct Seam { bf16x8 qr[8]; bf16x8 st_v0, st_v1, st_k0, st_k1; };
#define ROWK(p, k0, rr) ((p) + (size_t)((k0) + (rr)) * KS + sc)
#define VMW() asm volatile("s_waitcnt vmcnt(0)" ::: "memory")
#define VMWN(n) asm volatile("s_waitcnt vmcnt(%0)" :: "i"(n) : "memory")
#define SLOAD_H(Kp, Vp, k0) do { S.st_v0 = load8(ROWK(Vp, k0, sr)); S.st_v1 = load8(ROWK(Vp, k0, 32 + sr));              \
                         S.st_k0 = load8(ROWK(Kp, k0, sr)); S.st_k1 = load8(ROWK(Kp, k0, 32 + sr)); } while (0)
#define SWRITE_HK(bf) do { *(bf16x8*)(K_lds + (bf) * SHM_K + kws) = S.st_k0; *(bf16x8*)(K_lds + (bf) * SHM_K + kws + 32 * 256) = S.st_k1; } while (0)
#define SWRITE_HV(bf) do { *(bf16x8*)(V_lds + (bf) * SHM_V + vst0) = S.st_v0; *(bf16x8*)(V_lds + (bf) * SHM_V + vst1) = S.st_v1; } while (0)
#define SWRITE_H(bf) do { SWRITE_HV(bf); SWRITE_HK(bf); } while (0)
__device__ __forceinline__ void attn_prime(const BlockRef& cur, char* lds, Seam& S) {
    const int tid = threadIdx.x, wid = __builtin_amdgcn_readfirstlane(tid >> 6), lane = tid & 63, r32 = lane & 31, hi = lane >> 5;
    const int sr = tid >> 4, sc = (tid & 15) * 8, kws = KSWZ(sr, sc * 2); char* K_lds = lds + 2 * SHM_V;
    for (int d0 = 0; d0 < 8; ++d0) S.qr[d0] = load8(cur.Q + (size_t)(wid * QBLK + r32) * QS + d0 * 16 + hi * 8);
    SLOAD_H(cur.K, cur.V, 0); VMW(); SWRITE_HK(0);
    __syncthreads();
}
__device__ __forceinline__ void attn_block(const BlockRef& cur, const BlockRef& nxt, char* lds, Seam& S) {
    const int tid = threadIdx.x, wid = __builtin_amdgcn_readfirstlane(tid >> 6), lane = tid & 63, r32 = lane & 31, hi = lane >> 5;
    const int NT = cur.P0 / KVBLK + QB / KVBLK;
    char* V_lds = lds; char* K_lds = lds + 2 * SHM_V;
    float* ws = (float*)(lds + 2 * SHM_V + 2 * SHM_K) + wid * 64; float* li_l = ws, * al_l = ws + 32;
    float m_reg = -1e30f, l_reg = 0; f32x16 o[4] = {};
    const int sr = tid >> 4, sc = (tid & 15) * 8, vst0 = v_st(sr, sc), vst1 = v_st(32 + sr, sc), kws = KSWZ(sr, sc * 2);
    const int vb0 = (int)(uintptr_t)V_lds + v_rd_base(lane);
    const bf16_t* Kh = cur.K; const bf16_t* Vh = cur.V;
    const u64* mrow = cur.MB + (size_t)(wid * QBLK + r32) * 32;
    u64 mw;
#define RESC(a) do { if (__any((a) < 1.f)) { if (hi == 0) al_l[r32] = (a); asm volatile("s_waitcnt lgkmcnt(0)" ::: "memory");              \
                     for (int d_ = 0; d_ < 4; ++d_) for (int r = 0; r < 16; ++r) o[d_][r] *= al_l[crow(r, hi)]; } } while (0)
#define KBASE(t) ((t) * KVBLK)
    constexpr int NQL = 8;
#define SEAM_K0() do { VMWN(NQL); SWRITE_HK(0); SBAR(); } while (0)
    f32x16 pA0, pA1, pB0, pB1; float mnA, mnB, alA, alB; bf16x8 pa0, pa1, pa2, pa3;
    SWRITE_HV(0); SBAR();
    if (NT > 1) { SLOAD_H(Kh, Vh, KBASE(1)); }
    mw = mrow[0];
    SBAR(); qkt<0>(pA0, pA1, K_lds, r32, hi, S.qr);
    mask_bits(pA0, pA1, mw, hi); partialSM(pA0, pA1, m_reg, mnA, alA);
    if (NT > 1) { VMW(); SWRITE_H(1); }
    __syncthreads();
#define HALF_STEP(PX0, PX1, mnX, alX, PY0, PY1, alY, t, KB, VB, SB) do {                                                      \
        SBAR(); mw = mrow[(t)]; qkt<KB>(PX0, PX1, K_lds, r32, hi, S.qr);                                             \
        finishSM(PY0, PY1, alY, l_reg, pa0, pa1, pa2, pa3); SBAR();                                                           \
        if ((t) + 1 < NT) { SLOAD_H(Kh, Vh, KBASE((t) + 1)); SBAR(); }                                               \
        pv_tile<VB>(o, vb0, pa0, pa1, pa2, pa3); mask_bits(PX0, PX1, mw, hi); partialSM(PX0, PX1, m_reg, mnX, alX);                                        \
        __syncthreads();                                                                                                      \
        if ((t) + 1 < NT) { VMW(); SWRITE_H(SB); }                                                                          \
        RESC(alX); __syncthreads(); } while (0)
    for (int t = 1; t + 1 < NT; t += 2) {
        HALF_STEP(pB0, pB1, mnB, alB, pA0, pA1, alA, t, 1, 0, 0);
        HALF_STEP(pA0, pA1, mnA, alA, pB0, pB1, alB, t + 1, 0, 1, 1);
    }
    SBAR(); mw = mrow[NT - 1]; qkt<1>(pB0, pB1, K_lds, r32, hi, S.qr); SBAR();
    SLOAD_H(nxt.K, nxt.V, 0); SBAR();
#pragma unroll
    for (int d0 = 0; d0 < 8; ++d0) S.qr[d0] = load8(nxt.Q + (size_t)(wid * QBLK + r32) * QS + d0 * 16 + hi * 8);
    SBAR();
    finishSM(pA0, pA1, alA, l_reg, pa0, pa1, pa2, pa3); SBAR();
    pv_tile<0>(o, vb0, pa0, pa1, pa2, pa3);
    mask_bits(pB0, pB1, mw, hi); partialSM(pB0, pB1, m_reg, mnB, alB); __syncthreads(); RESC(alB);
    finishSM(pB0, pB1, alB, l_reg, pa0, pa1, pa2, pa3); SBAR(); pv_tile<1>(o, vb0, pa0, pa1, pa2, pa3);
    SBAR(); SEAM_K0();
    if (hi == 0) li_l[r32] = l_reg; asm volatile("s_waitcnt lgkmcnt(0)" ::: "memory");
    float rli[16];
#pragma unroll
    for (int r = 0; r < 16; ++r) rli[r] = __builtin_amdgcn_rcpf(li_l[crow(r, hi)]);
    bf16_t* Ow = cur.O + (size_t)(wid * QBLK) * QS;
#pragma unroll
    for (int r = 0; r < 16; ++r) { const int orow = crow(r, hi);
#pragma unroll
        for (int d0 = 0; d0 < 4; ++d0) { const float v = o[d0][r] * rli[r];
            const float vn = __shfl_xor(v, 1);
            if ((r32 & 1) == 0) *(unsigned*)(Ow + (size_t)orow * QS + d0 * 32 + r32) = cvt_pk_bf16(v, vn); } }
    __syncthreads();
#undef RESC
#undef KBASE
#undef SEAM_K0
#undef HALF_STEP
}
#undef ROWK
#undef VMW
#undef VMWN
#undef SLOAD_H
#undef SWRITE_HK
#undef SWRITE_HV
#undef SWRITE_H
#undef KSWZ
}
__device__ __forceinline__ void sample_attn_unit(int u, int tid, int lane, int wave, LAS unsigned char* lds, const bf16_t* __restrict__ qn, const int* __restrict__ sidx, const int* __restrict__ pt,
                                                 const float* __restrict__ ck, const float* __restrict__ cv, const float* __restrict__ out, bf16_t* __restrict__ oatt) {
    const int b = u >> 3, t = (u >> 1) & 3, kvh = u & 1; const size_t row = (size_t)TP + 4 * b + t;
    LAS unsigned char* kv = lds; LAS int* lidx = (LAS int*)(lds + 69632); LAS float* lq = (LAS float*)(lds + 70656); LAS float* lp = (LAS float*)(lds + 72704);
    LAS float* lred = (LAS float*)(lds + 76800); LAS float* lo2 = (LAS float*)(lds + 77056);
    if (tid < 256) lidx[tid] = sidx[(b * 4 + t) * 256 + tid];
    lq[tid] = bf2f(qn[row * 1024 + kvh * 512 + tid]);
    __syncthreads();
#pragma unroll 4
    for (int kk = 0; kk < 32; ++kk) { const int key = wave * 32 + kk; const int idx = lidx[key];
        const float* src = idx < PAST ? ck + (((size_t)pt[b * NPG + (idx >> 7)] * PAGE + (idx & 127)) * 2 + kvh) * 128 : out + O_KS + ((size_t)(b * 4 + idx - PAST) * 2 + kvh) * 128;
        const f32x2 v = *(const f32x2*)(src + 2 * lane); *(LAS unsigned*)(kv + key * 272 + 4 * lane) = cvt_pk_bf16(v.x, v.y); }
    __syncthreads();
    const int key = tid & 255, hp = tid >> 8;
    float s0 = 0.f, s1 = 0.f;
    { const LAS unsigned char* kr = kv + key * 272; const LAS float* q0 = lq + (2 * hp) * 128; const LAS float* q1 = q0 + 128;
#pragma unroll
      for (int c = 0; c < 16; ++c) { const u32x4 w = *(const LAS u32x4*)(kr + 16 * c); f32x4 a, bb; unpack8(w, a, bb);
          const f32x4 qa = *(const LAS f32x4*)(q0 + 8 * c), qb = *(const LAS f32x4*)(q0 + 8 * c + 4), ra = *(const LAS f32x4*)(q1 + 8 * c), rb = *(const LAS f32x4*)(q1 + 8 * c + 4);
          s0 += (a[0] * qa[0] + a[1] * qa[1]) + (a[2] * qa[2] + a[3] * qa[3]) + (bb[0] * qb[0] + bb[1] * qb[1]) + (bb[2] * qb[2] + bb[3] * qb[3]);
          s1 += (a[0] * ra[0] + a[1] * ra[1]) + (a[2] * ra[2] + a[3] * ra[3]) + (bb[0] * rb[0] + bb[1] * rb[1]) + (bb[2] * rb[2] + bb[3] * rb[3]); } }
    s0 *= 0.08838834764831845f; s1 *= 0.08838834764831845f;
    float m0 = s0, m1 = s1;
#pragma unroll
    for (int o = 1; o < 64; o <<= 1) { m0 = fmaxf(m0, __shfl_xor(m0, o)); m1 = fmaxf(m1, __shfl_xor(m1, o)); }
    if (lane == 0) { lred[wave * 2] = m0; lred[wave * 2 + 1] = m1; }
    __syncthreads();
    { const int w0 = hp * 4; m0 = fmaxf(fmaxf(lred[w0 * 2], lred[w0 * 2 + 2]), fmaxf(lred[w0 * 2 + 4], lred[w0 * 2 + 6])); m1 = fmaxf(fmaxf(lred[w0 * 2 + 1], lred[w0 * 2 + 3]), fmaxf(lred[w0 * 2 + 5], lred[w0 * 2 + 7])); }
    const float p0 = __expf(s0 - m0), p1 = __expf(s1 - m1);
    lp[(2 * hp) * 256 + key] = p0; lp[(2 * hp + 1) * 256 + key] = p1;
    const float t0 = wave_sum(p0), t1 = wave_sum(p1);
    if (lane == 0) { lred[16 + wave * 2] = t0; lred[16 + wave * 2 + 1] = t1; }
    __syncthreads();
#pragma unroll 4
    for (int kk = 0; kk < 32; ++kk) { const int ky = wave * 32 + kk; const int idx = lidx[ky];
        const float* src = idx < PAST ? cv + (((size_t)pt[b * NPG + (idx >> 7)] * PAGE + (idx & 127)) * 2 + kvh) * 128 : out + O_VS + ((size_t)(b * 4 + idx - PAST) * 2 + kvh) * 128;
        const f32x2 v = *(const f32x2*)(src + 2 * lane); *(LAS unsigned*)(kv + ky * 256 + 4 * lane) = cvt_pk_bf16(v.x, v.y); }
    __syncthreads();
    const int dp = lane, head = wave & 3, kh = wave >> 2;
    float o0 = 0.f, o1 = 0.f;
#pragma unroll 8
    for (int k = kh * 128; k < kh * 128 + 128; ++k) { const unsigned w = *(const LAS unsigned*)(kv + k * 256 + 4 * dp); const float p = lp[head * 256 + k]; o0 += p * bf_lo(w); o1 += p * bf_hi(w); }
    if (kh == 1) { lo2[head * 128 + 2 * dp] = o0; lo2[head * 128 + 2 * dp + 1] = o1; }
    __syncthreads();
    if (kh == 0) { const int hq = head >> 1, hb = head & 1; const int w0 = hq * 4;
        const float sum = (lred[16 + w0 * 2 + hb] + lred[16 + w0 * 2 + 2 + hb]) + (lred[16 + w0 * 2 + 4 + hb] + lred[16 + w0 * 2 + 6 + hb]);
        const float inv = 1.0f / sum; o0 = (o0 + lo2[head * 128 + 2 * dp]) * inv; o1 = (o1 + lo2[head * 128 + 2 * dp + 1]) * inv;
        *(unsigned*)(oatt + row * 1024 + (kvh * 4 + head) * 128 + 2 * dp) = cvt_pk_bf16(o0, o1); }
    __syncthreads();
}
__device__ __forceinline__ void ld8bf(const bf16_t* p, float (&v)[8]) { const u32x4 a = *(const u32x4*)p; v[0] = bf_lo(a.x); v[1] = bf_hi(a.x); v[2] = bf_lo(a.y); v[3] = bf_hi(a.y); v[4] = bf_lo(a.z); v[5] = bf_hi(a.z); v[6] = bf_lo(a.w); v[7] = bf_hi(a.w); }
__device__ __forceinline__ void ld8f(const float* p, float (&v)[8]) { const f32x4 a = *(const f32x4*)p, b = *(const f32x4*)(p + 4); v[0] = a.x; v[1] = a.y; v[2] = a.z; v[3] = a.w; v[4] = b.x; v[5] = b.y; v[6] = b.z; v[7] = b.w; }
__device__ __forceinline__ void st8f(float* p, const float (&v)[8]) { *(f32x4*)p = (f32x4){v[0], v[1], v[2], v[3]}; *(f32x4*)(p + 4) = (f32x4){v[4], v[5], v[6], v[7]}; }
__device__ __forceinline__ void conv_item(int rblk, int cg, int lane, const bf16_t* __restrict__ up, bf16_t* __restrict__ act, const float* __restrict__ cw, const float* __restrict__ cb,
                                          const float* __restrict__ sconv, float* __restrict__ out) {
    const int col = 512 * cg + 8 * lane; if (col >= DFF) return;
    float wg[3][8], wv[3][8], bg[8], bv[8], g2[8], g1[8], v2[8], v1[8];
#pragma unroll
    for (int j = 0; j < 3; ++j) { ld8f(cw + (size_t)j * DFF2 + col, wg[j]); ld8f(cw + (size_t)j * DFF2 + DFF + col, wv[j]); }
    ld8f(cb + col, bg); ld8f(cb + DFF + col, bv);
    size_t row0; int nrows; int tbase; int b; const bool samp = rblk >= 512;
    if (!samp) { b = rblk >> 5; tbase = (rblk & 31) * 64; row0 = (size_t)b * SEQ + tbase; nrows = 64;
        if (tbase == 0) {
#pragma unroll
            for (int e = 0; e < 8; ++e) { g2[e] = 0.f; g1[e] = 0.f; v2[e] = 0.f; v1[e] = 0.f; } }
        else { ld8bf(up + (row0 - 2) * DFF2 + col, g2); ld8bf(up + (row0 - 1) * DFF2 + col, g1); ld8bf(up + (row0 - 2) * DFF2 + DFF + col, v2); ld8bf(up + (row0 - 1) * DFF2 + DFF + col, v1); } }
    else { b = rblk - 512; tbase = 0; row0 = (size_t)TP + 4 * b; nrows = 4;
        ld8f(sconv + ((size_t)b * 2 + 0) * DFF2 + col, g2); ld8f(sconv + ((size_t)b * 2 + 1) * DFF2 + col, g1); ld8f(sconv + ((size_t)b * 2 + 0) * DFF2 + DFF + col, v2); ld8f(sconv + ((size_t)b * 2 + 1) * DFF2 + DFF + col, v1); }
#pragma unroll 2
    for (int r = 0; r < nrows; ++r) {
        float gc[8], vc[8], a[8];
        ld8bf(up + (row0 + r) * DFF2 + col, gc); ld8bf(up + (row0 + r) * DFF2 + DFF + col, vc);
#pragma unroll
        for (int e = 0; e < 8; ++e) { const float cgt = wg[0][e] * g2[e] + wg[1][e] * g1[e] + wg[2][e] * gc[e] + bg[e]; const float cvl = wv[0][e] * v2[e] + wv[1][e] * v1[e] + wv[2][e] * vc[e] + bv[e]; a[e] = gelu_tanh(cgt) * cvl; }
        u32x4 w; w.x = cvt_pk_bf16(a[0], a[1]); w.y = cvt_pk_bf16(a[2], a[3]); w.z = cvt_pk_bf16(a[4], a[5]); w.w = cvt_pk_bf16(a[6], a[7]);
        *(u32x4*)(act + (row0 + r) * DFF + col) = w;
        const int t = tbase + r;
        if (!samp && t >= SEQ - 2) { float* o = out + O_CVP + ((size_t)b * 2 + (t - (SEQ - 2))) * DFF2; st8f(o + col, gc); st8f(o + DFF + col, vc); }
        if (samp && t >= DT - 2) { float* o = out + O_CVS + ((size_t)b * 2 + (t - (DT - 2))) * DFF2; st8f(o + col, gc); st8f(o + DFF + col, vc); }
#pragma unroll
        for (int e = 0; e < 8; ++e) { g2[e] = g1[e]; g1[e] = gc[e]; v2[e] = v1[e]; v1[e] = vc[e]; }
    }
}
constexpr int NPH = 13;
#ifndef MK_REP
#define MK_REP {1,1,1,1,1,1,1,1,1,1,1,1,1}
#endif
__device__ constexpr int kRep[NPH] = MK_REP;
#ifndef MK_N_LAUNCHES
#define MK_N_LAUNCHES 1
#endif
struct Args { const void* in[36]; float* out; unsigned char* ws; int ph_lo, ph_hi, bar_region, pad; };

__global__ void __launch_bounds__(NWAVES * 64, 2) fwd(Args args) {
    extern __shared__ __attribute__((aligned(16))) unsigned char lds_raw[];
    LAS unsigned char* lds = (LAS unsigned char*)lds_raw;
    const int tid = threadIdx.x, lane = tid & 63, wave = __builtin_amdgcn_readfirstlane(tid >> 6);
    const int G = gridDim.x; const int bx = blockIdx.x; const int vcu = (G % 8 == 0) ? (bx % 8) * (G / 8) + bx / 8 : bx;
    const int gw = vcu * NWAVES + wave, NGW = G * NWAVES;
    unsigned char* ws = args.ws; float* out = args.out;
    const float* x_p = (const float*)args.in[0]; const float* x_s = (const float*)args.in[1];
    const float* cache_k = (const float*)args.in[2]; const float* cache_v = (const float*)args.in[3]; const float* cache_ik = (const float*)args.in[4];
    const float* st_re = (const float*)args.in[5]; const float* st_im = (const float*)args.in[6]; const float* st_conv = (const float*)args.in[7];
    const int* ptab = (const int*)args.in[8]; const float* p_p = (const float*)args.in[9]; const float* p_s = (const float*)args.in[10];
    const float* g_mix = (const float*)args.in[11]; const float* w_in = (const float*)args.in[12]; const float* g_q = (const float*)args.in[13]; const float* g_k = (const float*)args.in[14];
    const float* a_re = (const float*)args.in[15]; const float* a_im = (const float*)args.in[16]; const float* log_dt = (const float*)args.in[17];
    const float* sb_re = (const float*)args.in[18]; const float* sb_im = (const float*)args.in[19]; const float* sc_re = (const float*)args.in[20]; const float* sc_im = (const float*)args.in[21];
    const float* ssm_d = (const float*)args.in[22]; const float* w_glu = (const float*)args.in[23]; const float* w_att = (const float*)args.in[24]; const float* w_ssm = (const float*)args.in[25];
    const float* w_o = (const float*)args.in[26]; const float* g_ffn = (const float*)args.in[27]; const float* w_up = (const float*)args.in[28]; const float* conv_w = (const float*)args.in[29];
    const float* conv_b = (const float*)args.in[30]; const float* w_down = (const float*)args.in[31]; const float* w_ple = (const float*)args.in[32]; const float* g_ple = (const float*)args.in[33];
    const float* g_pg = (const float*)args.in[34]; const float* w_pg = (const float*)args.in[35];
    float* RT = (float*)(ws + WS_RT); unsigned char* SSC = ws + WS_SSC;
    bf16_t* WIN = (bf16_t*)(ws + WS_WIN); bf16_t* WGLU = (bf16_t*)(ws + WS_WGLU); bf16_t* WATT = (bf16_t*)(ws + WS_WATT); bf16_t* WSSM = (bf16_t*)(ws + WS_WSSM); bf16_t* WO = (bf16_t*)(ws + WS_WO);
    bf16_t* WUP = (bf16_t*)(ws + WS_WUP); bf16_t* WDN = (bf16_t*)(ws + WS_WDN); bf16_t* WPLE = (bf16_t*)(ws + WS_WPLE); bf16_t* WPG = (bf16_t*)(ws + WS_WPG);
    bf16_t* H = (bf16_t*)(ws + WS_H); bf16_t* PBF = (bf16_t*)(ws + WS_PBF); bf16_t* PLER = (bf16_t*)(ws + WS_PLER); float* RS0 = (float*)(ws + WS_RSP); float* SSQ1 = (float*)(ws + WS_RSP + 262144); float* SSQ2 = (float*)(ws + WS_RSP + 524288); float* SSQP = (float*)(ws + WS_RSP + 786432);
    bf16_t* PROJ = (bf16_t*)(ws + WS_PROJ); bf16_t* QN = (bf16_t*)(ws + WS_QN); bf16_t* KN = (bf16_t*)(ws + WS_KN); bf16_t* VB = (bf16_t*)(ws + WS_VB); bf16_t* IQ = (bf16_t*)(ws + WS_IQ);
    bf16_t* IKR = (bf16_t*)(ws + WS_IKR); float* IW = (float*)(ws + WS_IW); float* SC = (float*)(ws + WS_SC); float* SSC2 = (float*)(ws + WS_SSC2); u64* BMK = (u64*)(ws + WS_BM); int* SIDX = (int*)(ws + WS_SIDX);
    bf16_t* OATT = (bf16_t*)(ws + WS_OATT); bf16_t* Z = (bf16_t*)(ws + WS_Z); bf16_t* Z2 = (bf16_t*)(ws + WS_Z2); f32x2* SE = (f32x2*)(ws + WS_SE); f32x2* SIN = (f32x2*)(ws + WS_SIN);
    bf16_t* MRG = (bf16_t*)(ws + WS_MRG); bf16_t* UP = (bf16_t*)(ws + WS_UP); bf16_t* ACT = (bf16_t*)(ws + WS_ACT);

    for (int u = tid; u < (LDS_BYTES - LDSCTL_OFF) / 4; u += NWAVES * 64) ((LAS unsigned*)(lds + LDSCTL_OFF))[u] = 0u;
    __syncthreads();
    const int lo = args.ph_lo, hi = args.ph_hi;
    XcdBarrier bar; bar.bar = (unsigned*)(ws + WS_CTL) + CW_BAR + args.bar_region * XCD_BAR_WORDS; bar.x = 0; bar.st = nullptr;
    if (hi - lo > 1) bar = xcd_barrier_post((unsigned*)(ws + WS_CTL) + CW_BAR + args.bar_region * XCD_BAR_WORDS, (volatile LAS unsigned*)(lds + MISC_OFF) + 8);
#define IN(k) (lo <= (k) && (k) < hi)
#define SEAM(k) do { if (IN(k) && IN((k) + 1)) xcd_barrier(bar); } while (0)
#define XROW(m) ((m) < TP ? x_p + (size_t)(m) * DM : x_s + (size_t)((m) - TP) * DM)
    const SsmConst sscn{(const float*)(SSC + SSC_ABAR), (const float*)(SSC + SSC_A32), (const bf16_t*)(SSC + SSC_BBT), (const bf16_t*)(SSC + SSC_CMT)};

    if (IN(0)) for (int rep_ = 0; rep_ < kRep[0]; ++rep_) {
        LAS float* scr = (LAS float*)(lds + wave * 16384);
        constexpr int I0 = (DM / 64) * (INWP / 32), I1 = (512 / 64) * (512 / 32), I2 = (1024 / 64) * (DM / 32), I3 = (512 / 64) * (DM / 32), I4 = (DM / 64) * (DM / 32),
                      I5 = (DM / 64) * (DFF2 / 32), I6 = (DFF / 64) * (DM / 32), I7 = (PLE / 64) * (DM / 32), I8 = (DM / 64) * (DM / 32);
        constexpr int NITEMS = I0 + I1 + I2 + I3 + I4 + I5 + I6 + I7 + I8;
        for (int it = gw; it < NITEMS; it += NGW) {
            int r = it;
            if (r < I0) { transpose_item(w_in, DM, INW, WIN, INWP / 32, scr, r, lane, g_mix); continue; } r -= I0;
            if (r < I1) { transpose_item(w_glu, 512, 512, WGLU, 512 / 32, scr, r, lane); continue; } r -= I1;
            if (r < I2) { transpose_item(w_att, 1024, DM, WATT, DM / 32, scr, r, lane); continue; } r -= I2;
            if (r < I3) { transpose_item(w_ssm, 512, DM, WSSM, DM / 32, scr, r, lane); continue; } r -= I3;
            if (r < I4) { transpose_item(w_o, DM, DM, WO, DM / 32, scr, r, lane); continue; } r -= I4;
            if (r < I5) { transpose_item(w_up, DM, DFF2, WUP, DFF2 / 32, scr, r, lane, g_ffn); continue; } r -= I5;
            if (r < I6) { transpose_item(w_down, DFF, DM, WDN, DM / 32, scr, r, lane); continue; } r -= I6;
            if (r < I7) { transpose_item(w_ple, PLE, DM, WPLE, DM / 32, scr, r, lane); continue; } r -= I7;
            transpose_item(w_pg, DM, DM, WPG, DM / 32, scr, r, lane, g_pg);
        }
        for (int m = gw; m < MR; m += NGW) {
            row_to_bf16_rstd(XROW(m), H + (size_t)m * DM, RS0 + m, lane);
            const float* pr = m < TP ? p_p + (size_t)m * PLE : p_s + (size_t)(m - TP) * PLE;
            const f32x4 v = *((const f32x4*)pr + lane); u32x2 w; w.x = cvt_pk_bf16(v.x, v.y); w.y = cvt_pk_bf16(v.z, v.w); *((u32x2*)(PBF + (size_t)m * PLE) + lane) = w;
        }
        for (int e = gw * 64 + lane; e < (SEQ + DT) * 24; e += NGW * 64) {
            const int pi = e / 24, i = e % 24; const double pos = pi < SEQ ? (double)pi : (double)(PAST + pi - SEQ);
            const double ex = i < 16 ? (double)i / 16.0 : (double)(i - 16) / 8.0; double inv, dum; cexp_d(-ex * 13.122363377404328, 0.0, 10, inv, dum);
            double c, s; cexp_d(0.0, pos * inv, 20, c, s);
            if (i < 16) { RT[pi * 48 + i] = (float)c; RT[pi * 48 + 16 + i] = (float)s; } else { RT[pi * 48 + 32 + (i - 16)] = (float)c; RT[pi * 48 + 40 + (i - 16)] = (float)s; }
        }
        for (int m = gw * 64 + lane; m < MP; m += NGW * 64) { SSQ1[m] = 0.f; SSQ2[m] = 0.f; SSQP[m] = 0.f; }
        for (int gn = gw * 64 + lane; gn < SG * SN; gn += NGW * 64) ssm_constants(gn, a_re, a_im, log_dt, sb_re, sb_im, sc_re, sc_im, SSC);
    }
    SEAM(0);
    if (IN(1)) for (int rep_ = 0; rep_ < kRep[1]; ++rep_) {
        { pg8::Gemm g{H, WIN, MP, INWP, DM, DM}; pg8::StaticOrder S; S.init(MP, INWP, G, bx); EpiStoreBf16<1, false> E{PROJ, INWP, RS0, nullptr};
          pg8::gemm_phase<EpiStoreBf16<1, false>, pg8::StaticOrder, true, true>(lds, g, S, E); }
        { pg8::Gemm g{PBF, WPLE, MP, DM, PLE, PLE}; pg8::StaticOrder S; S.init(MP, DM, G, bx); EpiStoreBf16<0, true> E{PLER, DM, nullptr, SSQP};
          pg8::gemm_phase<EpiStoreBf16<0, true>, pg8::StaticOrder, true, true>(lds, g, S, E); }
    }
    SEAM(1);
    if (IN(2)) for (int rep_ = 0; rep_ < kRep[2]; ++rep_) {
        for (int task = gw; task < SSM_NCH * SG; task += NGW) ssm_task<0>(0, task & 31, task >> 5, lane, sscn, PROJ, ssm_d, SE, SIN, nullptr, nullptr, Z, nullptr, nullptr);
        for (int row = gw; row < MR; row += NGW) ta_row(row, lane, PROJ, RT, g_q, g_k, QN, KN, VB, IQ, IKR, IW, out);
    }
    SEAM(2);
    if (IN(3)) for (int rep_ = 0; rep_ < kRep[3]; ++rep_) {
        for (int u = vcu; u < 256; u += G) { const int b = u >> 4, y = u & 15; idx_prompt_block(b, y, wave, lane, IQ, IKR, IW, SC); idx_prompt_block(b, 31 - y, wave, lane, IQ, IKR, IW, SC); }
        for (int u = vcu; u < 512; u += G) idx_sample_unit(u >> 4, u & 15, wave, lane, IQ, IKR, IW, cache_ik, ptab, SSC2);
        for (int idx = gw * 64 + lane; idx < NB * SG * SN; idx += NGW * 64) ssm_carry(idx, sscn.a32, SE, SIN, out + O_SRP, out + O_SIP);
    }
    SEAM(3);
    if (IN(4)) for (int rep_ = 0; rep_ < kRep[4]; ++rep_) {
        for (int r = vcu; r < TS; r += G) select_sample_row(r, tid, lane, wave, SSC2, SIDX, (LAS unsigned*)lds);
        for (int k = gw; k < TP; k += NGW) { const int b = k >> 11, t0 = k & (SEQ - 1); const int t = (b & 1) ? (SEQ - 1 - t0) : t0; select_prompt_row(__builtin_amdgcn_readfirstlane(b * SEQ + t), lane, SC, BMK); }
        for (int task = gw; task < SSM_NCH * SG + 2 * SG; task += NGW) {
            if (task < SSM_NCH * SG) ssm_task<1>(0, task & 31, task >> 5, lane, sscn, PROJ, ssm_d, SE, SIN, nullptr, nullptr, Z, nullptr, nullptr);
            else { const int k = task - SSM_NCH * SG; ssm_task<2>(k >> 5, k & 31, 0, lane, sscn, PROJ, ssm_d, SE, SIN, st_re, st_im, Z, out + O_SRS, out + O_SIS); }
        }
    }
    SEAM(4);
    if (IN(5)) for (int rep_ = 0; rep_ < kRep[5]; ++rep_) {
        {
            const int total = NB * NH * 4;
            auto mkref = [&](int L, int pass) { const int gq = L & 3, y = (L >> 2) & 3, kvh = (L >> 4) & 1, b = L >> 5; const int h = kvh * 4 + gq, qb = pass ? 7 - y : y;
                att::BlockRef r; const size_t q0 = ((size_t)b * SEQ + (size_t)qb * 256) * 1024 + h * 128;
                r.Q = QN + q0; r.O = OATT + q0; r.K = KN + (size_t)b * SEQ * 256 + kvh * 128; r.V = VB + (size_t)b * SEQ * 256 + kvh * 128; r.MB = BMK + ((size_t)b * SEQ + (size_t)qb * 256) * 32; r.P0 = qb * 256; return r; };
            int L = vcu;
            if (L < total) {
                int pass = 0; att::BlockRef cur = mkref(L, 0); att::Seam S;
                att::attn_prime(cur, (char*)lds_raw, S);
                for (;;) {
                    const bool more_pass = pass == 0, more_item = L + G < total, last = !more_pass && !more_item;
                    int passn = pass + 1, Ln = L; if (!more_pass) { passn = 0; Ln = more_item ? L + G : L; }
                    const att::BlockRef nxt = last ? cur : mkref(Ln, passn);
                    att::attn_block(cur, nxt, (char*)lds_raw, S);
                    if (last) break;
                    cur = nxt; pass = passn; L = Ln;
                }
            }
            VM_WAIT(); __syncthreads();
        }
        for (int u = vcu; u < 256; u += G) sample_attn_unit(u, tid, lane, wave, lds, QN, SIDX, ptab, cache_k, cache_v, out, OATT);
        { pg8::Gemm g{Z, WGLU, MP, 512, 512, 512}; pg8::StaticOrder S; S.init(MP, 512, G, bx); EpiGlu E{Z, Z2, 512};
          pg8::gemm_phase<EpiGlu, pg8::StaticOrder, true, true>(lds, g, S, E); }
    }
    SEAM(5);
    if (IN(6)) for (int rep_ = 0; rep_ < kRep[6]; ++rep_) { pg8::Gemm g{OATT, WATT, MP, DM, 1024, 1024}; pg8::StaticOrder S; S.init(MP, DM, G, bx); EpiGate<false> E{PROJ + C_GA, INWP, MRG, DM};
        pg8::gemm_phase<EpiGate<false>, pg8::StaticOrder, true, true>(lds, g, S, E); }
    SEAM(6);
    if (IN(7)) { pg8::Gemm g{Z2, WSSM, MP, DM, 512, 512}; pg8::StaticOrder S; S.init(MP, DM, G, bx); EpiGate<true> E{PROJ + C_GS, INWP, MRG, DM};
        pg8::gemm_phase<EpiGate<true>, pg8::StaticOrder, true, true>(lds, g, S, E); }
    SEAM(7);
    if (IN(8)) for (int rep_ = 0; rep_ < kRep[8]; ++rep_) { pg8::Gemm g{MRG, WO, MP, DM, DM, DM}; pg8::StaticOrder S; S.init(MP, DM, G, bx); EpiResidBf E{H, SSQ1};
        pg8::gemm_phase<EpiResidBf, pg8::StaticOrder, true, true>(lds, g, S, E); }
    SEAM(8);
    if (IN(9)) for (int rep_ = 0; rep_ < kRep[9]; ++rep_) { pg8::Gemm g{H, WUP, MP, DFF2, DM, DM}; pg8::StaticOrder S; S.init(MP, DFF2, G, bx); EpiStoreBf16<2, false> E{UP, DFF2, SSQ1, nullptr};
        pg8::gemm_phase<EpiStoreBf16<2, false>, pg8::StaticOrder, true, true>(lds, g, S, E); }
    SEAM(9);
    if (IN(10)) for (int rep_ = 0; rep_ < kRep[10]; ++rep_) { for (int it = gw; it < (512 + DB) * 11; it += NGW) conv_item(it / 11, it % 11, lane, UP, ACT, conv_w, conv_b, st_conv, out); }
    SEAM(10);
    if (IN(11)) { pg8::Gemm g{ACT, WDN, MP, DM, DFF, DFF}; pg8::StaticOrder S; S.init(MP, DM, G, bx); EpiResidBf E{H, SSQ2};
        pg8::gemm_phase<EpiResidBf, pg8::StaticOrder, true, true>(lds, g, S, E); }
    SEAM(11);
    if (IN(12)) { pg8::Gemm g{H, WPG, MP, DM, DM, DM}; pg8::StaticOrder S; S.init(MP, DM, G, bx); EpiPg E{out + O_Y, H, PLER, SSQ2, SSQP, g_ple};
        pg8::gemm_phase<EpiPg, pg8::StaticOrder, true, true>(lds, g, S, E); }
#undef IN
#undef SEAM
#undef XROW
}

extern "C" void kernel_launch(void* const* d_in, const int* in_sizes, int n_in, void* d_out, int out_size, void* d_ws, size_t ws_size, hipStream_t stream) {
    static int grid = 0;
    if (grid == 0) {
        if (n_in != 36 || out_size != (int)O_END || ws_size < WS_END) { fprintf(stderr, "kernel_launch: unexpected shapes (n_in %d, out %d, ws %zu; want 36, %zu, >= %zu)\n", n_in, out_size, ws_size, (size_t)O_END, (size_t)WS_END); grid = -1; return; }
        int dev = 0, cus = 0, per_cu = 0;
        if (hipGetDevice(&dev) != hipSuccess || hipDeviceGetAttribute(&cus, hipDeviceAttributeMultiprocessorCount, dev) != hipSuccess) { grid = -1; return; }
        if (hipFuncSetAttribute((const void*)fwd, hipFuncAttributeMaxDynamicSharedMemorySize, LDS_BYTES) != hipSuccess) { fprintf(stderr, "kernel_launch: hipFuncSetAttribute failed\n"); grid = -1; return; }
        if (hipOccupancyMaxActiveBlocksPerMultiprocessor(&per_cu, (const void*)fwd, NWAVES * 64, LDS_BYTES) != hipSuccess || per_cu < 1) fprintf(stderr, "kernel_launch: occupancy query reports %d\n", per_cu);
        (void)hipGetLastError();
        grid = cus;
    }
    if (grid < 0) return;
    if (hipMemsetAsync((char*)d_ws + WS_CTL, 0, CTL_ZERO_BYTES, stream) != hipSuccess) return;
    Args a{};
    for (int i = 0; i < 36; ++i) a.in[i] = d_in[i];
    a.out = (float*)d_out; a.ws = (unsigned char*)d_ws;
    const int nl = MK_N_LAUNCHES;
    for (int li = 0; li < nl; ++li) {
        a.ph_lo = (NPH * li) / nl; a.ph_hi = (NPH * (li + 1)) / nl; a.bar_region = li; a.pad = 0;
        hipLaunchKernelGGL(fwd, dim3(grid), dim3(NWAVES * 64), LDS_BYTES, stream, a);
    }
}
```

Measured before the change: 5.301 ms.

## Add skinny GEMMs for sample rows, bracketed top-k threshold search, prefetching in TA and SSM

Several separate changes land together. The 128 sample rows are split out of the big padded GEMMs into a dedicated skinny MFMA GEMM with split-K reduction through LDS, so the main GEMMs cover only the prompt rows. The 32-step radix bit search for the top-256 threshold is replaced by a float bracketing search (secant steps mixed with bisection) that may converge in fewer count passes. TA row processing now prefetches the next row's raw data, and the SSM scan buffers the u loads four steps ahead. Multiplier macros that repeat each phase are also added, all defaulting to 1.

```diff
diff --git a/kernel.hip b/kernel.hip
--- a/kernel.hip
+++ b/kernel.hip
@@ -331,6 +331,34 @@
         EPI_ROWS_END
     }
 };
+template <class Epi>
+__device__ __forceinline__ void skinny_gemm(LAS unsigned char* lds, const bf16_t* __restrict__ A, int lda, const bf16_t* __restrict__ Bt, int K, int N, const Epi& E, int vcu, int G, int wave, int lane) {
+    const int rg = wave & 3, kh = wave >> 2, cq = lane >> 4, Kh = K >> 1;
+    LAS f32x4* red = (LAS f32x4*)lds;
+    for (int u = vcu; u < N / 8; u += G) {
+        const int cs = u >> 1, rh = u & 1; const int row = TP + 64 * rh + 16 * rg + (lane & 15);
+        const bf16_t* ap = A + (size_t)row * lda + kh * Kh + 8 * cq;
+        const bf16_t* bp = Bt + (size_t)(16 * cs + (lane & 15)) * K + kh * Kh + 8 * cq;
+        f32x4 acc = {0.f, 0.f, 0.f, 0.f};
+#pragma unroll 8
+        for (int k0 = 0; k0 < Kh; k0 += 32) acc = __builtin_amdgcn_mfma_f32_16x16x32_bf16(*(const bf16x8*)(bp + k0), *(const bf16x8*)(ap + k0), acc, 0, 0, 0);
+        if (kh == 1) red[rg * 64 + lane] = acc;
+        __syncthreads();
+        if (kh == 0) { acc += red[rg * 64 + lane]; E(row, 16 * cs + 4 * cq, acc, lane); }
+        __syncthreads();
+    }
+}
+__device__ __forceinline__ f32x4 ld4bf(const bf16_t* p) { const u32x2 w = *(const u32x2*)p; return (f32x4){bf_lo(w.x), bf_hi(w.x), bf_lo(w.y), bf_hi(w.y)}; }
+__device__ __forceinline__ void st4bf(bf16_t* p, const f32x4 v) { u32x2 w; w.x = cvt_pk_bf16(v[0], v[1]); w.y = cvt_pk_bf16(v[2], v[3]); *(u32x2*)p = w; }
+struct SkGlu { const bf16_t* Z; bf16_t* O; __device__ __forceinline__ void operator()(int row, int col, f32x4 acc, int) const { const size_t o = (size_t)row * 512 + col; st4bf(O + o, ld4bf(Z + o) * sig4(acc)); } };
+template <bool ADD> struct SkGate { const bf16_t* Gt; int ldg; bf16_t* O;
+    __device__ __forceinline__ void operator()(int row, int col, f32x4 acc, int) const { f32x4 r = sig4(ld4bf(Gt + (size_t)row * ldg + col)) * acc; bf16_t* op = O + (size_t)row * DM + col; if (ADD) r += ld4bf(op); st4bf(op, r); } };
+struct SkResid { bf16_t* X; float* ssq;
+    __device__ __forceinline__ void operator()(int row, int col, f32x4 acc, int lane) const { bf16_t* p = X + (size_t)row * DM + col; const f32x4 x = ld4bf(p) + acc; st4bf(p, x);
+        float part = sq4(x); part += __shfl_xor(part, 16); part += __shfl_xor(part, 32); if (lane < 16) atomicAdd(ssq + row, part); } };
+struct SkPg { float* out; const bf16_t* x2; const bf16_t* pr; const float* ssq2; const float* ssqp; const float* gp;
+    __device__ __forceinline__ void operator()(int row, int col, f32x4 acc, int) const { const float r2 = 1.0f / sqrtf(ssq2[row] * (1.f / DM) + EPS), rp = 1.0f / sqrtf(ssqp[row] * (1.f / DM) + EPS);
+        const size_t o = (size_t)row * DM + col; *(f32x4*)(out + o) = ld4bf(x2 + o) + sig4(acc * r2) * ld4bf(pr + o) * *(const f32x4*)(gp + col) * rp; } };
 #define XB_TMO      128
 #define XB_XCNT(j)  (256  + 64 * (j))
 #define XB_XSUB(j)  (1280 + 64 * (j))
@@ -463,21 +491,33 @@
 #pragma unroll
     for (int i = 0; i < 8; ++i) { const float c = rt[32 + i], s = rt[40 + i]; const float x1 = v[i], x2 = v[8 + i]; v[i] = x1 * c - x2 * s; v[8 + i] = x2 * c + x1 * s; }
 }
-__device__ __forceinline__ void ta_row(int row, int lane, const bf16_t* __restrict__ proj, const float* __restrict__ RT, const float* __restrict__ gq, const float* __restrict__ gk,
-                                       bf16_t* __restrict__ qn, bf16_t* __restrict__ kn, bf16_t* __restrict__ vb, bf16_t* __restrict__ iqr, bf16_t* __restrict__ ikr, float* __restrict__ iws, float* __restrict__ out) {
-    const bf16_t* pr = proj + (size_t)row * INWP;
+__device__ __forceinline__ void up16(const u32x4 a, const u32x4 b, float (&v)[16]) {
+    v[0] = bf_lo(a.x); v[1] = bf_hi(a.x); v[2] = bf_lo(a.y); v[3] = bf_hi(a.y); v[4] = bf_lo(a.z); v[5] = bf_hi(a.z); v[6] = bf_lo(a.w); v[7] = bf_hi(a.w);
+    v[8] = bf_lo(b.x); v[9] = bf_hi(b.x); v[10] = bf_lo(b.y); v[11] = bf_hi(b.y); v[12] = bf_lo(b.z); v[13] = bf_hi(b.z); v[14] = bf_lo(b.w); v[15] = bf_hi(b.w);
+}
+struct TaRaw { u32x4 q0, q1, k0, k1, v0, v1, i0, i1, j0, j1; unsigned w; };
+__device__ __forceinline__ void ta_load(int row, int lane, const bf16_t* __restrict__ proj, TaRaw& R) {
+    const bf16_t* pr = proj + (size_t)row * INWP; const int l15 = lane & 15, l3 = lane & 3;
+    R.q0 = *(const u32x4*)(pr + C_Q + 16 * lane); R.q1 = *(const u32x4*)(pr + C_Q + 16 * lane + 8);
+    R.k0 = *(const u32x4*)(pr + C_K + 16 * l15); R.k1 = *(const u32x4*)(pr + C_K + 16 * l15 + 8);
+    R.v0 = *(const u32x4*)(pr + C_V + 16 * l15); R.v1 = *(const u32x4*)(pr + C_V + 16 * l15 + 8);
+    R.i0 = *(const u32x4*)(pr + C_IQ + 16 * lane); R.i1 = *(const u32x4*)(pr + C_IQ + 16 * lane + 8);
+    R.j0 = *(const u32x4*)(pr + C_IK + 16 * l3); R.j1 = *(const u32x4*)(pr + C_IK + 16 * l3 + 8);
+    R.w = pr[C_IW + l15];
+}
+__device__ __forceinline__ void ta_compute(int row, int lane, const TaRaw& R, const float* __restrict__ RT, const float* __restrict__ gq, const float* __restrict__ gk,
+                                           bf16_t* __restrict__ qn, bf16_t* __restrict__ kn, bf16_t* __restrict__ vb, bf16_t* __restrict__ iqr, bf16_t* __restrict__ ikr, float* __restrict__ iws, float* __restrict__ out) {
     const int pi = row < TP ? (row & (SEQ - 1)) : SEQ + ((row - TP) & 3);
     const float* rt = RT + pi * 48;
     const bool isp = row < TP; const int rs = isp ? row : row - TP;
     float v[16];
-    ld16bf(pr + C_Q + 16 * lane, v); norm_rope128(v, lane & 7, gq, rt); st16bf(qn + (size_t)row * 1024 + 16 * lane, v);
-    { const int l = lane & 15; ld16bf(pr + C_K + 16 * l, v); norm_rope128(v, l & 7, gk, rt);
+    up16(R.q0, R.q1, v); norm_rope128(v, lane & 7, gq, rt); st16bf(qn + (size_t)row * 1024 + 16 * lane, v);
+    { const int l = lane & 15; up16(R.k0, R.k1, v); norm_rope128(v, l & 7, gk, rt);
       if (lane < 16) { st16bf(kn + (size_t)row * 256 + 16 * l, v); st16f(out + (isp ? O_KP : O_KS) + (size_t)rs * 256 + 16 * l, v); } }
-    if (lane < 16) { ld16bf(pr + C_V + 16 * lane, v); *(u32x4*)(vb + (size_t)row * 256 + 16 * lane) = *(const u32x4*)(pr + C_V + 16 * lane); *(u32x4*)(vb + (size_t)row * 256 + 16 * lane + 8) = *(const u32x4*)(pr + C_V + 16 * lane + 8);
-      st16f(out + (isp ? O_VP : O_VS) + (size_t)rs * 256 + 16 * lane, v); }
-    ld16bf(pr + C_IQ + 16 * lane, v); if ((lane & 3) == 0) rope64(v, rt); st16bf(iqr + (size_t)row * 1024 + 16 * lane, v);
-    if (lane < 4) { ld16bf(pr + C_IK + 16 * lane, v); if (lane == 0) rope64(v, rt); st16bf(ikr + (size_t)row * 64 + 16 * lane, v); st16f(out + (isp ? O_IKP : O_IKS) + (size_t)rs * 64 + 16 * lane, v); }
-    if (lane < 16) iws[(size_t)row * 16 + lane] = bf2f(pr[C_IW + lane]) * IDX_SCALE;
+    if (lane < 16) { up16(R.v0, R.v1, v); *(u32x4*)(vb + (size_t)row * 256 + 16 * lane) = R.v0; *(u32x4*)(vb + (size_t)row * 256 + 16 * lane + 8) = R.v1; st16f(out + (isp ? O_VP : O_VS) + (size_t)rs * 256 + 16 * lane, v); }
+    up16(R.i0, R.i1, v); if ((lane & 3) == 0) rope64(v, rt); st16bf(iqr + (size_t)row * 1024 + 16 * lane, v);
+    if (lane < 4) { up16(R.j0, R.j1, v); if (lane == 0) rope64(v, rt); st16bf(ikr + (size_t)row * 64 + 16 * lane, v); st16f(out + (isp ? O_IKP : O_IKS) + (size_t)rs * 64 + 16 * lane, v); }
+    if (lane < 16) iws[(size_t)row * 16 + lane] = bf2f((bf16_t)R.w) * IDX_SCALE;
 }
 __device__ __forceinline__ bf16x8 as_bf16x8(const u32x4 w) { return __builtin_bit_cast(bf16x8, w); }
 __device__ __forceinline__ void idx_load_a(const bf16_t* __restrict__ iqr, size_t row0, int lane, bf16x8 (&a)[4]) {
@@ -549,57 +589,85 @@
     }
 }
 __device__ __forceinline__ unsigned fkey(float v) { const unsigned u = __float_as_uint(v); return (u >> 31) ? ~u : (u | 0x80000000u); }
+__device__ __forceinline__ float fkey_inv(unsigned k) { return __uint_as_float((k >> 31) ? (k ^ 0x80000000u) : ~k); }
+struct Bracket { float a, b, fa, fb, thr; int side, it; bool done; };
+__device__ __forceinline__ void br_init(Bracket& B, float lo, float hi, int n, int cnt_hi) {
+    B.a = lo; B.b = hi; B.fa = (float)(n - 256); B.fb = (float)(cnt_hi - 256); B.thr = lo; B.side = 0; B.it = 0; B.done = false;
+    if (cnt_hi >= 256) { B.thr = hi; B.done = true; }
+    if (n <= 256) { B.thr = lo; B.done = true; }
+}
+__device__ __forceinline__ float br_next(Bracket& B) {
+    float c;
+    if (B.it % 3 == 2) { const unsigned ka = fkey(B.a), kb = fkey(B.b); if (kb - ka <= 1u) { B.done = true; return B.a; } c = fkey_inv(ka + ((kb - ka) >> 1)); }
+    else { c = B.a + (B.b - B.a) * (B.fa / (B.fa - B.fb)); if (!(c > B.a) || !(c < B.b)) c = 0.5f * (B.a + B.b);
+           if (!(c > B.a) || !(c < B.b)) { const unsigned ka = fkey(B.a), kb = fkey(B.b); if (kb - ka <= 1u) { B.done = true; return B.a; } c = fkey_inv(ka + ((kb - ka) >> 1)); } }
+    ++B.it; if (B.it > 120) B.done = true;
+    return c;
+}
+__device__ __forceinline__ void br_update(Bracket& B, float c, int cnt) {
+    const float f = (float)(cnt - 256);
+    if (cnt == 256) { B.thr = c; B.done = true; return; }
+    if (cnt > 256) { B.a = c; B.fa = f; B.thr = c; if (B.side == 1) B.fb *= 0.5f; B.side = 1; }
+    else { B.b = c; B.fb = f; if (B.side == -1) B.fa *= 0.5f; B.side = -1; }
+}
 __device__ __forceinline__ void select_prompt_row(int row, int lane, const float* __restrict__ sc, u64* __restrict__ bm) {
     const int t = row & (SEQ - 1);
     u64 myword = 0ull;
     if (t < 256) {
         const int n = t + 1 - 64 * lane; myword = n >= 64 ? ~0ull : (n > 0 ? ((1ull << n) - 1ull) : 0ull);
     } else {
-        unsigned key[32]; const int nreg = (t >> 6) + 1; const float* sr = sc + (size_t)row * SEQ;
-#pragma unroll
-        for (int j = 0; j < 32; ++j) { key[j] = 0u; if (j < nreg) { const int s = 64 * j + lane; if (s <= t) key[j] = fkey(sr[s]); } }
-        unsigned T = 0u;
+        float v[32]; const int nreg = (t >> 6) + 1; const float* sr = sc + (size_t)row * SEQ; const float NINF = -__builtin_inff();
+#pragma unroll
+        for (int j = 0; j < 32; ++j) { v[j] = NINF; if (j < nreg) { const int s = 64 * j + lane; if (s <= t) v[j] = sr[s]; } }
+        float mx = v[0], mn = (lane <= t) ? v[0] : __builtin_inff();
+#pragma unroll
+        for (int j = 1; j < 32; ++j) { mx = fmaxf(mx, v[j]); mn = fminf(mn, v[j] == NINF ? __builtin_inff() : v[j]); }
+#pragma unroll
+        for (int o = 1; o < 64; o <<= 1) { mx = fmaxf(mx, __shfl_xor(mx, o)); mn = fminf(mn, __shfl_xor(mn, o)); }
+#define CNT_GE(c, dst) do { int cnt_ = 0; _Pragma("unroll") for (int gq = 0; gq < 4; ++gq) if (8 * gq < nreg) { _Pragma("unroll") for (int j = 8 * gq; j < 8 * gq + 8; ++j) cnt_ += __popcll(__ballot(v[j] >= (c))); __builtin_amdgcn_sched_barrier(0); } dst = cnt_; } while (0)
+        mx = __builtin_bit_cast(float, __builtin_amdgcn_readfirstlane(__builtin_bit_cast(int, mx))); mn = __builtin_bit_cast(float, __builtin_amdgcn_readfirstlane(__builtin_bit_cast(int, mn)));
+        int chi; CNT_GE(mx, chi);
+        Bracket B; br_init(B, mn, mx, t + 1, chi);
 #pragma unroll 1
-        for (int bit = 31; bit >= 0; --bit) {
-            const unsigned cand = T | (1u << bit); int cnt = 0;
-#pragma unroll
-            for (int gq = 0; gq < 4; ++gq) if (8 * gq < nreg) {
-#pragma unroll
-                for (int j = 8 * gq; j < 8 * gq + 8; ++j) cnt += __popcll(__ballot(key[j] >= cand)); }
-            if (cnt >= 256) { T = cand; if (cnt == 256) break; }
-        }
-#pragma unroll
-        for (int j = 0; j < 32; ++j) { const u64 w = __ballot(key[j] >= T); if (lane == j) myword = w; }
+        while (!B.done) { const float c = br_next(B); if (B.done) break; int cnt; CNT_GE(c, cnt); br_update(B, c, cnt); }
+        const float thr = B.thr;
+#pragma unroll
+        for (int j = 0; j < 32; ++j) { const u64 w = __ballot(v[j] >= thr); if (lane == j) myword = w; if ((j & 7) == 7) __builtin_amdgcn_sched_barrier(0); }
+#undef CNT_GE
     }
     if (lane < 32) bm[(size_t)row * 32 + lane] = myword;
 }
 __device__ __forceinline__ void select_sample_row(int r, int tid, int lane, int wave, const float* __restrict__ ssc, int* __restrict__ sidx, LAS unsigned* red) {
-    const int L = PAST + 1 + (r & 3);
-    unsigned key[33]; const float* sr = ssc + (size_t)r * SSTR;
-#pragma unroll
-    for (int j = 0; j < 33; ++j) { const int s = j * 512 + tid; key[j] = s < L ? fkey(sr[s]) : 0u; }
-    unsigned T = 0u;
+    const int L = PAST + 1 + (r & 3); const float NINF = -__builtin_inff();
+    float v[33]; const float* sr = ssc + (size_t)r * SSTR;
+#pragma unroll
+    for (int j = 0; j < 33; ++j) { const int s = j * 512 + tid; v[j] = s < L ? sr[s] : NINF; }
+    LAS float* redf = (LAS float*)red;
+    float mx = v[0], mn = v[0];
+#pragma unroll
+    for (int j = 1; j < 33; ++j) { mx = fmaxf(mx, v[j]); mn = fminf(mn, v[j] == NINF ? __builtin_inff() : v[j]); }
+#pragma unroll
+    for (int o = 1; o < 64; o <<= 1) { mx = fmaxf(mx, __shfl_xor(mx, o)); mn = fminf(mn, __shfl_xor(mn, o)); }
+    if (lane == 0) { redf[32 + wave] = mx; redf[40 + wave] = mn; }
+    __syncthreads();
+#pragma unroll
+    for (int w = 0; w < 8; ++w) { mx = fmaxf(mx, redf[32 + w]); mn = fminf(mn, redf[40 + w]); }
+    mx = __builtin_bit_cast(float, __builtin_amdgcn_readfirstlane(__builtin_bit_cast(int, mx))); mn = __builtin_bit_cast(float, __builtin_amdgcn_readfirstlane(__builtin_bit_cast(int, mn)));
+    int par = 0;
+#define BCNT_GE(c, dst) do { int c_ = 0; _Pragma("unroll") for (int j = 0; j < 33; ++j) c_ += (v[j] >= (c)) ? 1 : 0; _Pragma("unroll") for (int o = 1; o < 64; o <<= 1) c_ += __shfl_xor(c_, o); \
+        LAS unsigned* buf_ = red + par * 8; par ^= 1; if (lane == 0) buf_[wave] = (unsigned)c_; __syncthreads(); int tot_ = 0; _Pragma("unroll") for (int w = 0; w < 8; ++w) tot_ += (int)buf_[w]; dst = __builtin_amdgcn_readfirstlane(tot_); } while (0)
+    int chi; BCNT_GE(mx, chi);
+    Bracket B; br_init(B, mn, mx, L, chi);
 #pragma unroll 1
-    for (int bit = 31; bit >= 0; --bit) {
-        const unsigned cand = T | (1u << bit); int c = 0;
-#pragma unroll
-        for (int j = 0; j < 33; ++j) c += (key[j] >= cand) ? 1 : 0;
-#pragma unroll
-        for (int o = 1; o < 64; o <<= 1) c += __shfl_xor(c, o);
-        LAS unsigned* buf = red + (bit & 1) * 8;
-        if (lane == 0) buf[wave] = (unsigned)c;
-        __syncthreads();
-        int tot = 0;
-#pragma unroll
-        for (int w = 0; w < 8; ++w) tot += (int)buf[w];
-        if (tot >= 256) { T = cand; if (tot == 256) break; }
-    }
+    while (!B.done) { const float c = br_next(B); if (B.done) break; int cnt; BCNT_GE(c, cnt); br_update(B, c, cnt); }
+#undef BCNT_GE
+    const float thr = B.thr;
     int c = 0;
 #pragma unroll
-    for (int j = 0; j < 33; ++j) c += (key[j] >= T) ? 1 : 0;
+    for (int j = 0; j < 33; ++j) c += (v[j] >= thr) ? 1 : 0;
     int incl = c;
 #pragma unroll
-    for (int o = 1; o < 64; o <<= 1) { const int v = __shfl_up(incl, o); if (lane >= o) incl += v; }
+    for (int o = 1; o < 64; o <<= 1) { const int x = __shfl_up(incl, o); if (lane >= o) incl += x; }
     __syncthreads();
     if (lane == 63) red[16 + wave] = (unsigned)incl;
     __syncthreads();
@@ -608,7 +676,7 @@
     for (int w = 0; w < 8; ++w) if (w < wave) base += (int)red[16 + w];
     int* so = sidx + r * 256;
 #pragma unroll
-    for (int j = 0; j < 33; ++j) if (key[j] >= T) { if (base < 256) so[base] = j * 512 + tid; ++base; }
+    for (int j = 0; j < 33; ++j) if (v[j] >= thr) { if (base < 256) so[base] = j * 512 + tid; ++base; }
     __syncthreads();
 }
 struct SsmConst { const float* abar; const float* a32; const bf16_t* bbt; const bf16_t* cmt; };
@@ -638,29 +706,39 @@
 #pragma unroll
             for (int m = 0; m < 16; ++m) { const f32x2 s = SIN[(((size_t)b * SSM_NCH + chunk) * SG + g) * SN + 16 * q + m]; sr[m] = s.x; si[m] = s.y; } } }
     const bf16_t* up = proj + row0 * INWP + C_U + 16 * g + 4 * q;
-    bf16x4 ucur = *(const bf16x4*)up;
+    constexpr int UB = 4;
+    bf16x4 ub[UB], un[UB];
+#pragma unroll
+    for (int i = 0; i < UB; ++i) ub[i] = *(const bf16x4*)(up + (size_t)i * INWP);
 #pragma unroll 1
-    for (int t = 0; t < nstep; ++t) {
-        bf16x4 unxt = ucur; if (t + 1 < nstep) unxt = *(const bf16x4*)(up + (size_t)(t + 1) * INWP);
-        f32x4 bu[8];
-#pragma unroll
-        for (int j = 0; j < 8; ++j) bu[j] = __builtin_amdgcn_mfma_f32_16x16x16bf16_1k(bbt[j], ucur, (f32x4){0.f, 0.f, 0.f, 0.f}, 0, 0, 0);
-#pragma unroll
-        for (int jh = 0; jh < 4; ++jh)
-#pragma unroll
-            for (int i = 0; i < 4; ++i) { const int m = 4 * jh + i; const float nr = ar[m] * sr[m] - ai[m] * si[m] + bu[2 * jh][i], ni = ar[m] * si[m] + ai[m] * sr[m] + bu[2 * jh + 1][i]; sr[m] = nr; si[m] = ni; }
-        if (MODE != 0) {
+    for (int t0 = 0; t0 < nstep; t0 += UB) {
+        if (t0 + UB < nstep) {
+#pragma unroll
+            for (int i = 0; i < UB; ++i) un[i] = *(const bf16x4*)(up + (size_t)(t0 + UB + i) * INWP); }
+#pragma unroll
+        for (int i = 0; i < UB; ++i) {
+            const bf16x4 ucur = ub[i]; const int t = t0 + i;
             f32x4 y = {0.f, 0.f, 0.f, 0.f};
 #pragma unroll
-            for (int j = 0; j < 4; ++j) { u32x4 w; w.x = cvt_pk_bf16(sr[4 * j], sr[4 * j + 1]); w.y = cvt_pk_bf16(sr[4 * j + 2], sr[4 * j + 3]); w.z = cvt_pk_bf16(si[4 * j], si[4 * j + 1]); w.w = cvt_pk_bf16(si[4 * j + 2], si[4 * j + 3]);
-                y = __builtin_amdgcn_mfma_f32_16x16x32_bf16(cmt[j], as_bf16x8(w), y, 0, 0, 0); }
-            const u32x2 uw = __builtin_bit_cast(u32x2, ucur);
-            const f32x4 uf = (f32x4){bf_lo(uw.x), bf_hi(uw.x), bf_lo(uw.y), bf_hi(uw.y)};
-            y += dv * uf;
-            u32x2 zo; zo.x = cvt_pk_bf16(gelu_tanh(y[0]), gelu_tanh(y[1])); zo.y = cvt_pk_bf16(gelu_tanh(y[2]), gelu_tanh(y[3]));
-            *(u32x2*)(zb + (row0 + t) * SSMW + 16 * g + 4 * q) = zo;
+            for (int jh = 0; jh < 4; ++jh) {
+                const f32x4 bur = __builtin_amdgcn_mfma_f32_16x16x16bf16_1k(bbt[2 * jh], ucur, (f32x4){0.f, 0.f, 0.f, 0.f}, 0, 0, 0);
+                const f32x4 bui = __builtin_amdgcn_mfma_f32_16x16x16bf16_1k(bbt[2 * jh + 1], ucur, (f32x4){0.f, 0.f, 0.f, 0.f}, 0, 0, 0);
+#pragma unroll
+                for (int ii = 0; ii < 4; ++ii) { const int m = 4 * jh + ii; const float nr = ar[m] * sr[m] - ai[m] * si[m] + bur[ii], ni = ar[m] * si[m] + ai[m] * sr[m] + bui[ii]; sr[m] = nr; si[m] = ni; }
+                if (MODE != 0) { u32x4 w; w.x = cvt_pk_bf16(sr[4 * jh], sr[4 * jh + 1]); w.y = cvt_pk_bf16(sr[4 * jh + 2], sr[4 * jh + 3]); w.z = cvt_pk_bf16(si[4 * jh], si[4 * jh + 1]); w.w = cvt_pk_bf16(si[4 * jh + 2], si[4 * jh + 3]);
+                    y = __builtin_amdgcn_mfma_f32_16x16x32_bf16(cmt[jh], as_bf16x8(w), y, 0, 0, 0); }
+            }
+            if (MODE != 0) {
+                const u32x2 uw = __builtin_bit_cast(u32x2, ucur);
+                const f32x4 uf = (f32x4){bf_lo(uw.x), bf_hi(uw.x), bf_lo(uw.y), bf_hi(uw.y)};
+                y += dv * uf;
+                u32x2 zo; zo.x = cvt_pk_bf16(gelu_tanh(y[0]), gelu_tanh(y[1])); zo.y = cvt_pk_bf16(gelu_tanh(y[2]), gelu_tanh(y[3]));
+                *(u32x2*)(zb + (row0 + t) * SSMW + 16 * g + 4 * q) = zo;
+            }
+            __builtin_amdgcn_sched_barrier(0);
         }
-        ucur = unxt;
+#pragma unroll
+        for (int i = 0; i < UB; ++i) ub[i] = un[i];
     }
     if (MODE == 0) {
         f32x2* e = SE + (((size_t)b * SSM_NCH + chunk) * SG + g) * SN + 16 * q;
@@ -676,9 +754,14 @@
     const int b = idx >> 11, gn = idx & 2047;
     const f32x2 a = *(const f32x2*)(a32 + (size_t)gn * 2);
     float sr = 0.f, si = 0.f;
-#pragma unroll 4
-    for (int j = 0; j < SSM_NCH; ++j) { const size_t o = ((size_t)b * SSM_NCH + j) * (SG * SN) + gn; SIN[o] = (f32x2){sr, si}; const f32x2 e = SE[o];
-        const float nr = a.x * sr - a.y * si + e.x, ni = a.x * si + a.y * sr + e.y; sr = nr; si = ni; }
+#pragma unroll 1
+    for (int jb = 0; jb < SSM_NCH; jb += 16) {
+        f32x2 e[16];
+#pragma unroll
+        for (int i = 0; i < 16; ++i) e[i] = SE[((size_t)b * SSM_NCH + jb + i) * (SG * SN) + gn];
+#pragma unroll
+        for (int i = 0; i < 16; ++i) { SIN[((size_t)b * SSM_NCH + jb + i) * (SG * SN) + gn] = (f32x2){sr, si}; const float nr = a.x * sr - a.y * si + e[i].x, ni = a.x * si + a.y * sr + e[i].y; sr = nr; si = ni; }
+    }
     ore[(size_t)b * (SG * SN) + gn] = sr; oim[(size_t)b * (SG * SN) + gn] = si;
 }
 __device__ __forceinline__ void ssm_constants(int gn, const float* __restrict__ a_re, const float* __restrict__ a_im, const float* __restrict__ log_dt, const float* __restrict__ b_re, const float* __restrict__ b_im,
@@ -964,6 +1047,36 @@
 __device__ constexpr int kRep[NPH] = MK_REP;
 #ifndef MK_N_LAUNCHES
 #define MK_N_LAUNCHES 1
+#endif
+#ifndef MUL_TA
+#define MUL_TA 1
+#endif
+#ifndef MUL_SSMA
+#define MUL_SSMA 1
+#endif
+#ifndef MUL_SEL
+#define MUL_SEL 1
+#endif
+#ifndef MUL_SSMC
+#define MUL_SSMC 1
+#endif
+#ifndef MUL_ATT
+#define MUL_ATT 1
+#endif
+#ifndef MUL_SATT
+#define MUL_SATT 1
+#endif
+#ifndef MUL_CONV
+#define MUL_CONV 1
+#endif
+#ifndef MUL_IDXP
+#define MUL_IDXP 1
+#endif
+#ifndef MUL_IDXS
+#define MUL_IDXS 1
+#endif
+#ifndef MUL_CARRY
+#define MUL_CARRY 1
 #endif
 struct Args { const void* in[36]; float* out; unsigned char* ws; int ph_lo, ph_hi, bar_region, pad; };
 
@@ -1044,20 +1157,21 @@
     }
     SEAM(1);
     if (IN(2)) for (int rep_ = 0; rep_ < kRep[2]; ++rep_) {
-        for (int task = gw; task < SSM_NCH * SG; task += NGW) ssm_task<0>(0, task & 31, task >> 5, lane, sscn, PROJ, ssm_d, SE, SIN, nullptr, nullptr, Z, nullptr, nullptr);
-        for (int row = gw; row < MR; row += NGW) ta_row(row, lane, PROJ, RT, g_q, g_k, QN, KN, VB, IQ, IKR, IW, out);
+        for (int task_ = gw; task_ < MUL_SSMA * SSM_NCH * SG; task_ += NGW) { const int task = task_ % (SSM_NCH * SG); ssm_task<0>(0, task & 31, task >> 5, lane, sscn, PROJ, ssm_d, SE, SIN, nullptr, nullptr, Z, nullptr, nullptr); }
+        { TaRaw Ra, Rb; if (gw < MR) ta_load(gw, lane, PROJ, Ra);
+          for (int row_ = gw; row_ < MUL_TA * MR; row_ += NGW) { const int row = row_ % MR; const int nx = row_ + NGW; if (nx < MUL_TA * MR) ta_load(nx % MR, lane, PROJ, Rb); ta_compute(row, lane, Ra, RT, g_q, g_k, QN, KN, VB, IQ, IKR, IW, out); Ra = Rb; } }
     }
     SEAM(2);
     if (IN(3)) for (int rep_ = 0; rep_ < kRep[3]; ++rep_) {
-        for (int u = vcu; u < 256; u += G) { const int b = u >> 4, y = u & 15; idx_prompt_block(b, y, wave, lane, IQ, IKR, IW, SC); idx_prompt_block(b, 31 - y, wave, lane, IQ, IKR, IW, SC); }
-        for (int u = vcu; u < 512; u += G) idx_sample_unit(u >> 4, u & 15, wave, lane, IQ, IKR, IW, cache_ik, ptab, SSC2);
-        for (int idx = gw * 64 + lane; idx < NB * SG * SN; idx += NGW * 64) ssm_carry(idx, sscn.a32, SE, SIN, out + O_SRP, out + O_SIP);
+        for (int u_ = vcu; u_ < MUL_IDXP * 256; u_ += G) { const int u = u_ & 255; const int b = u >> 4, y = u & 15; idx_prompt_block(b, y, wave, lane, IQ, IKR, IW, SC); idx_prompt_block(b, 31 - y, wave, lane, IQ, IKR, IW, SC); }
+        for (int u_ = vcu; u_ < MUL_IDXS * 512; u_ += G) { const int u = u_ & 511; idx_sample_unit(u >> 4, u & 15, wave, lane, IQ, IKR, IW, cache_ik, ptab, SSC2); }
+        if (lane < 16) for (int idx_ = gw * 16 + lane; idx_ < MUL_CARRY * NB * SG * SN; idx_ += NGW * 16) { const int idx = idx_ % (NB * SG * SN); ssm_carry(idx, sscn.a32, SE, SIN, out + O_SRP, out + O_SIP); }
     }
     SEAM(3);
     if (IN(4)) for (int rep_ = 0; rep_ < kRep[4]; ++rep_) {
         for (int r = vcu; r < TS; r += G) select_sample_row(r, tid, lane, wave, SSC2, SIDX, (LAS unsigned*)lds);
-        for (int k = gw; k < TP; k += NGW) { const int b = k >> 11, t0 = k & (SEQ - 1); const int t = (b & 1) ? (SEQ - 1 - t0) : t0; select_prompt_row(__builtin_amdgcn_readfirstlane(b * SEQ + t), lane, SC, BMK); }
-        for (int task = gw; task < SSM_NCH * SG + 2 * SG; task += NGW) {
+        for (int k_ = gw; k_ < MUL_SEL * TP; k_ += NGW) { const int k = k_ % TP; const int b = k >> 11, t0 = k & (SEQ - 1); const int t = (b & 1) ? (SEQ - 1 - t0) : t0; select_prompt_row(__builtin_amdgcn_readfirstlane(b * SEQ + t), lane, SC, BMK); }
+        for (int task_ = gw; task_ < MUL_SSMC * (SSM_NCH * SG + 2 * SG); task_ += NGW) { const int task = task_ % (SSM_NCH * SG + 2 * SG);
             if (task < SSM_NCH * SG) ssm_task<1>(0, task & 31, task >> 5, lane, sscn, PROJ, ssm_d, SE, SIN, nullptr, nullptr, Z, nullptr, nullptr);
             else { const int k = task - SSM_NCH * SG; ssm_task<2>(k >> 5, k & 31, 0, lane, sscn, PROJ, ssm_d, SE, SIN, st_re, st_im, Z, out + O_SRS, out + O_SIS); }
         }
@@ -1065,8 +1179,8 @@
     SEAM(4);
     if (IN(5)) for (int rep_ = 0; rep_ < kRep[5]; ++rep_) {
         {
-            const int total = NB * NH * 4;
-            auto mkref = [&](int L, int pass) { const int gq = L & 3, y = (L >> 2) & 3, kvh = (L >> 4) & 1, b = L >> 5; const int h = kvh * 4 + gq, qb = pass ? 7 - y : y;
+            const int total = MUL_ATT * NB * NH * 4;
+            auto mkref = [&](int L_, int pass) { const int L = L_ % (NB * NH * 4); const int gq = L & 3, y = (L >> 2) & 3, kvh = (L >> 4) & 1, b = L >> 5; const int h = kvh * 4 + gq, qb = pass ? 7 - y : y;
                 att::BlockRef r; const size_t q0 = ((size_t)b * SEQ + (size_t)qb * 256) * 1024 + h * 128;
                 r.Q = QN + q0; r.O = OATT + q0; r.K = KN + (size_t)b * SEQ * 256 + kvh * 128; r.V = VB + (size_t)b * SEQ * 256 + kvh * 128; r.MB = BMK + ((size_t)b * SEQ + (size_t)qb * 256) * 32; r.P0 = qb * 256; return r; };
             int L = vcu;
@@ -1084,29 +1198,35 @@
             }
             VM_WAIT(); __syncthreads();
         }
-        for (int u = vcu; u < 256; u += G) sample_attn_unit(u, tid, lane, wave, lds, QN, SIDX, ptab, cache_k, cache_v, out, OATT);
-        { pg8::Gemm g{Z, WGLU, MP, 512, 512, 512}; pg8::StaticOrder S; S.init(MP, 512, G, bx); EpiGlu E{Z, Z2, 512};
+        for (int u_ = vcu; u_ < MUL_SATT * 256; u_ += G) { const int u = u_ & 255; sample_attn_unit(u, tid, lane, wave, lds, QN, SIDX, ptab, cache_k, cache_v, out, OATT); }
+        { SkGlu Es{Z, Z2}; skinny_gemm(lds, Z, 512, WGLU, 512, 512, Es, vcu, G, wave, lane); }
+        { pg8::Gemm g{Z, WGLU, TP, 512, 512, 512}; pg8::StaticOrder S; S.init(TP, 512, G, bx); EpiGlu E{Z, Z2, 512};
           pg8::gemm_phase<EpiGlu, pg8::StaticOrder, true, true>(lds, g, S, E); }
     }
     SEAM(5);
-    if (IN(6)) for (int rep_ = 0; rep_ < kRep[6]; ++rep_) { pg8::Gemm g{OATT, WATT, MP, DM, 1024, 1024}; pg8::StaticOrder S; S.init(MP, DM, G, bx); EpiGate<false> E{PROJ + C_GA, INWP, MRG, DM};
+    if (IN(6)) for (int rep_ = 0; rep_ < kRep[6]; ++rep_) { { SkGate<false> Es{PROJ + C_GA, INWP, MRG}; skinny_gemm(lds, OATT, 1024, WATT, 1024, DM, Es, vcu, G, wave, lane); }
+        pg8::Gemm g{OATT, WATT, TP, DM, 1024, 1024}; pg8::StaticOrder S; S.init(TP, DM, G, bx); EpiGate<false> E{PROJ + C_GA, INWP, MRG, DM};
         pg8::gemm_phase<EpiGate<false>, pg8::StaticOrder, true, true>(lds, g, S, E); }
     SEAM(6);
-    if (IN(7)) { pg8::Gemm g{Z2, WSSM, MP, DM, 512, 512}; pg8::StaticOrder S; S.init(MP, DM, G, bx); EpiGate<true> E{PROJ + C_GS, INWP, MRG, DM};
+    if (IN(7)) { { SkGate<true> Es{PROJ + C_GS, INWP, MRG}; skinny_gemm(lds, Z2, 512, WSSM, 512, DM, Es, vcu, G, wave, lane); }
+        pg8::Gemm g{Z2, WSSM, TP, DM, 512, 512}; pg8::StaticOrder S; S.init(TP, DM, G, bx); EpiGate<true> E{PROJ + C_GS, INWP, MRG, DM};
         pg8::gemm_phase<EpiGate<true>, pg8::StaticOrder, true, true>(lds, g, S, E); }
     SEAM(7);
-    if (IN(8)) for (int rep_ = 0; rep_ < kRep[8]; ++rep_) { pg8::Gemm g{MRG, WO, MP, DM, DM, DM}; pg8::StaticOrder S; S.init(MP, DM, G, bx); EpiResidBf E{H, SSQ1};
+    if (IN(8)) for (int rep_ = 0; rep_ < kRep[8]; ++rep_) { { SkResid Es{H, SSQ1}; skinny_gemm(lds, MRG, DM, WO, DM, DM, Es, vcu, G, wave, lane); }
+        pg8::Gemm g{MRG, WO, TP, DM, DM, DM}; pg8::StaticOrder S; S.init(TP, DM, G, bx); EpiResidBf E{H, SSQ1};
         pg8::gemm_phase<EpiResidBf, pg8::StaticOrder, true, true>(lds, g, S, E); }
     SEAM(8);
     if (IN(9)) for (int rep_ = 0; rep_ < kRep[9]; ++rep_) { pg8::Gemm g{H, WUP, MP, DFF2, DM, DM}; pg8::StaticOrder S; S.init(MP, DFF2, G, bx); EpiStoreBf16<2, false> E{UP, DFF2, SSQ1, nullptr};
         pg8::gemm_phase<EpiStoreBf16<2, false>, pg8::StaticOrder, true, true>(lds, g, S, E); }
     SEAM(9);
-    if (IN(10)) for (int rep_ = 0; rep_ < kRep[10]; ++rep_) { for (int it = gw; it < (512 + DB) * 11; it += NGW) conv_item(it / 11, it % 11, lane, UP, ACT, conv_w, conv_b, st_conv, out); }
+    if (IN(10)) for (int rep_ = 0; rep_ < kRep[10]; ++rep_) { for (int it_ = gw; it_ < MUL_CONV * (512 + DB) * 11; it_ += NGW) { const int it = it_ % ((512 + DB) * 11); conv_item(it / 11, it % 11, lane, UP, ACT, conv_w, conv_b, st_conv, out); } }
     SEAM(10);
-    if (IN(11)) { pg8::Gemm g{ACT, WDN, MP, DM, DFF, DFF}; pg8::StaticOrder S; S.init(MP, DM, G, bx); EpiResidBf E{H, SSQ2};
+    if (IN(11)) { { SkResid Es{H, SSQ2}; skinny_gemm(lds, ACT, DFF, WDN, DFF, DM, Es, vcu, G, wave, lane); }
+        pg8::Gemm g{ACT, WDN, TP, DM, DFF, DFF}; pg8::StaticOrder S; S.init(TP, DM, G, bx); EpiResidBf E{H, SSQ2};
         pg8::gemm_phase<EpiResidBf, pg8::StaticOrder, true, true>(lds, g, S, E); }
     SEAM(11);
-    if (IN(12)) { pg8::Gemm g{H, WPG, MP, DM, DM, DM}; pg8::StaticOrder S; S.init(MP, DM, G, bx); EpiPg E{out + O_Y, H, PLER, SSQ2, SSQP, g_ple};
+    if (IN(12)) { { SkPg Es{out + O_Y, H, PLER, SSQ2, SSQP, g_ple}; skinny_gemm(lds, H, DM, WPG, DM, DM, Es, vcu, G, wave, lane); }
+        pg8::Gemm g{H, WPG, TP, DM, DM, DM}; pg8::StaticOrder S; S.init(TP, DM, G, bx); EpiPg E{out + O_Y, H, PLER, SSQ2, SSQP, g_ple};
         pg8::gemm_phase<EpiPg, pg8::StaticOrder, true, true>(lds, g, S, E); }
 #undef IN
 #undef SEAM
```

Measured after the change: 5.082 ms. 4.1% less time.
